# Kernel tuning notes

Measured on AMD Instinct MI355X. Metric: run time of the kernel, lower is better.

The kernel has to match this reference:

```python
"""Hybrid autoregressive decoder trunk: 4 interleaved post-norm (DeepNorm) layers.

Layer i uses token mixer (i mod 3): 0 = RetNet multi-scale retention (chunkwise recurrent),
1 = sliding-window GQA with attention sinks and a shared T5 relative-position bias,
2 = RWKV-7 time mixing. Every layer is followed by a gated MLP with a causal depthwise
conv (width 3) between up-projection and activation, then a gated per-layer input embedding.

Inputs:  x (BATCH, SEQ, D_MODEL) float32, p (DEPTH, BATCH, SEQ, PLE_DIM) float32, weights.
Output:  (BATCH, SEQ, D_MODEL).
"""
import jax
import jax.numpy as jnp
from jax import lax
import numpy as np

D_MODEL = 2048
BATCH = 2
SEQ = 8192
DEPTH = 4

N_MIXERS = 3
N_RET_LAYERS = (DEPTH + 2) // 3
N_SWA_LAYERS = (DEPTH + 1) // 3
N_RWKV_LAYERS = DEPTH // 3

RET_HEADS = 8
RET_QK_DIM = D_MODEL // RET_HEADS
RET_V_DIM = 2 * D_MODEL // RET_HEADS
RET_CHUNK = 128
RET_GN_EPS = 1e-5
ROPE_BASE = 10000.0

SWA_HEAD_DIM = 64
SWA_Q_HEADS = D_MODEL // SWA_HEAD_DIM
SWA_KV_HEADS = SWA_Q_HEADS // 8
SWA_WINDOW = 128
SWA_BLOCK = SWA_WINDOW
REL_BUCKETS = 32
REL_MAX_DIST = SWA_WINDOW
NEG_INF = -1e30

RWKV_HEAD_DIM = 64
RWKV_HEADS = D_MODEL // RWKV_HEAD_DIM
RWKV_DECAY_LORA = 96
RWKV_AAA_LORA = 96
RWKV_GATE_LORA = 256
RWKV_GN_EPS = 64e-5

D_FF = 5504
CONV_WIDTH = 3

PLE_DIM = 256

LN_EPS = 1e-5
DEEPNORM_ALPHA = (2.0 * DEPTH) ** 0.25
DEEPNORM_BETA = (8.0 * DEPTH) ** -0.25


def _layer_norm(x, gain, bias):
    xf = x.astype(jnp.float32)
    mu = jnp.mean(xf, axis=-1, keepdims=True)
    var = jnp.mean(jnp.square(xf - mu), axis=-1, keepdims=True)
    return ((xf - mu) * lax.rsqrt(var + LN_EPS)).astype(x.dtype) * gain + bias


def _head_norm(x, gain, bias, eps):
    xf = x.astype(jnp.float32)
    mu = jnp.mean(xf, axis=-1, keepdims=True)
    var = jnp.mean(jnp.square(xf - mu), axis=-1, keepdims=True)
    y = (xf - mu) * lax.rsqrt(var + eps) * gain.astype(jnp.float32)
    if bias is not None:
        y = y + bias.astype(jnp.float32)
    return y


def _rotary(x, pos):
    d = x.shape[-1]
    inv = 1.0 / (ROPE_BASE ** (jnp.arange(0, d, 2, dtype=jnp.float32) / d))
    ang = pos.astype(jnp.float32)[:, None] * inv[None, :]
    cos = jnp.cos(ang)[None, :, None, :].astype(x.dtype)
    sin = jnp.sin(ang)[None, :, None, :].astype(x.dtype)
    x1, x2 = x[..., : d // 2], x[..., d // 2:]
    return jnp.concatenate([x1 * cos - x2 * sin, x1 * sin + x2 * cos], axis=-1)


def _retention(x, w_in, gn_gain, w_out):
    """RetNet multi-scale retention, chunkwise recurrent form. x (B,S,D) -> (B,S,D)."""
    B, S, _ = x.shape
    H, dk, dv, C = RET_HEADS, RET_QK_DIM, RET_V_DIM, RET_CHUNK
    N = S // C
    proj = x @ w_in
    q, k, v, g = jnp.split(proj, [H * dk, 2 * H * dk, 2 * H * dk + H * dv], axis=-1)
    pos = jnp.arange(S)
    q = _rotary(q.reshape(B, S, H, dk), pos)
    k = _rotary(k.reshape(B, S, H, dk), pos) * (dk ** -0.5)
    v = v.reshape(B, S, H, dv)

    log_gamma = jnp.log(1.0 - 2.0 ** (-5.0 - jnp.arange(H, dtype=jnp.float32)))
    idx = jnp.arange(C, dtype=jnp.float32)
    diff = idx[:, None] - idx[None, :]
    decay_mask = jnp.where(diff >= 0, jnp.exp(log_gamma[:, None, None] * jnp.maximum(diff, 0.0)), 0.0)
    q_decay = jnp.exp(log_gamma[None, :] * (idx[:, None] + 1.0))
    k_decay = jnp.exp(log_gamma[None, :] * (C - 1.0 - idx[:, None]))
    chunk_decay = jnp.exp(log_gamma * C)

    qc = q.reshape(B, N, C, H, dk)
    kc = k.reshape(B, N, C, H, dk)
    vc = v.reshape(B, N, C, H, dv)
    scores = jnp.einsum('bnihd,bnjhd->bnhij', qc, kc) * decay_mask.astype(x.dtype)
    inner = jnp.einsum('bnhij,bnjhe->bnihe', scores, vc)

    def step(R, inp):
        q_n, k_n, v_n = inp
        cross = jnp.einsum('bihd,bhde->bihe', q_n, R) * q_decay[None, :, :, None]
        R = R * chunk_decay[None, :, None, None] + jnp.einsum(
            'bjhd,bjhe->bhde', k_n * k_decay[None, :, :, None], v_n)
        return R, cross

    R0 = jnp.zeros((B, H, dk, dv), jnp.float32)
    to_chunks = lambda t: jnp.transpose(t, (1, 0, 2, 3, 4))
    _, cross = lax.scan(step, R0, (to_chunks(qc), to_chunks(kc), to_chunks(vc)))
    cross = jnp.transpose(cross, (1, 0, 2, 3, 4))

    o = (inner + cross).reshape(B, S, H, dv)
    o = _head_norm(o, gn_gain.reshape(H, dv), None, RET_GN_EPS).astype(x.dtype)
    o = jax.nn.silu(g) * o.reshape(B, S, H * dv)
    return o @ w_out


def _t5_buckets(dist):
    n = np.maximum(dist, 0)
    max_exact = REL_BUCKETS // 2
    large = max_exact + (np.log(np.maximum(n, 1) / max_exact) / np.log(REL_MAX_DIST / max_exact)
                         * (REL_BUCKETS - max_exact)).astype(np.int32)
    large = np.minimum(large, REL_BUCKETS - 1)
    return np.where(n < max_exact, n, large).astype(np.int32)


def _swa_attention(x, w_qkv, sinks, w_out, rel_bias):
    """Sliding-window GQA (window 128) with per-head sinks and T5 bias, banded blocks."""
    B, S, _ = x.shape
    Hq, Hkv, hd, C = SWA_Q_HEADS, SWA_KV_HEADS, SWA_HEAD_DIM, SWA_BLOCK
    G = Hq // Hkv
    N = S // C
    qkv = x @ w_qkv
    q, k, v = jnp.split(qkv, [Hq * hd, (Hq + Hkv) * hd], axis=-1)
    q = q.reshape(B, N, C, Hkv, G, hd) * (hd ** -0.5)
    k = k.reshape(B, N, C, Hkv, hd)
    v = v.reshape(B, N, C, Hkv, hd)

    def with_prev(t):
        prev = jnp.pad(t, ((0, 0), (1, 0), (0, 0), (0, 0), (0, 0)))[:, :-1]
        return jnp.concatenate([prev, t], axis=2)

    kb, vb = with_prev(k), with_prev(v)

    qi = np.arange(C)[:, None]
    kj = np.arange(2 * C)[None, :]
    dist = qi + C - kj
    in_window = jnp.asarray((dist >= 0) & (dist < SWA_WINDOW))
    not_pad = (jnp.arange(N)[:, None, None] > 0) | jnp.asarray(kj >= C)[None]
    valid = in_window[None] & not_pad
    bias = rel_bias[_t5_buckets(dist)]
    bias = jnp.transpose(bias, (2, 0, 1)).reshape(Hkv, G, C, 2 * C).astype(jnp.float32)

    scores = jnp.einsum('bnihgd,bnjhd->bnhgij', q, kb).astype(jnp.float32) + bias[None, None]
    scores = jnp.where(valid[None, :, None, None], scores, NEG_INF)
    sink = sinks.reshape(Hkv, G).astype(jnp.float32)[None, None, :, :, None, None]
    m = jnp.maximum(jnp.max(scores, axis=-1, keepdims=True), sink)
    pexp = jnp.exp(scores - m)
    denom = jnp.sum(pexp, axis=-1, keepdims=True) + jnp.exp(sink - m)
    probs = (pexp / denom).astype(x.dtype)
    o = jnp.einsum('bnhgij,bnjhd->bnihgd', probs, vb).reshape(B, S, Hq * hd)
    return o @ w_out


def _rwkv7_time_mix(x, mix, w_rkv, w0, w1, w2, a0, a1, a2, g1, g2, k_k, k_a, r_k,
                    gn_gain, gn_bias, w_out):
    """RWKV-7 time mixing: data-dependent decay, DPLR vector-valued state update."""
    B, S, D = x.shape
    H, hd = RWKV_HEADS, RWKV_HEAD_DIM
    x_prev = jnp.pad(x, ((0, 0), (1, 0), (0, 0)))[:, :-1]
    xx = x_prev - x
    xr, xw, xk, xv, xa, xg = [x + xx * mix[i] for i in range(6)]
    r, k, v = jnp.einsum('tbsd,tde->tbse', jnp.stack([xr, xk, xv]), w_rkv)
    log_w = -jax.nn.softplus(-(w0 + jnp.tanh(xw @ w1) @ w2)) - 0.5
    decay = jnp.exp(-jnp.exp(log_w.astype(jnp.float32)))
    a = jax.nn.sigmoid(a0 + (xa @ a1) @ a2)
    g = jax.nn.sigmoid(xg @ g1) @ g2
    kk = (k * k_k).reshape(B, S, H, hd).astype(jnp.float32)
    kk = kk / jnp.maximum(jnp.sqrt(jnp.sum(kk * kk, axis=-1, keepdims=True)), 1e-12)
    k = k * (1.0 + (a - 1.0) * k_a)

    heads = lambda t: t.reshape(B, S, H, hd).astype(jnp.float32)
    r_h, k_h, v_h, a_h, w_h = heads(r), heads(k), heads(v), heads(a), heads(decay)
    a_vec = -kk
    b_vec = kk * a_h

    def step(state, inp):
        r_t, w_t, k_t, v_t, av_t, bv_t = inp
        sa = jnp.einsum('bhvk,bhk->bhv', state, av_t)
        state = (state * w_t[:, :, None, :] + sa[..., None] * bv_t[:, :, None, :]
                 + v_t[..., None] * k_t[:, :, None, :])
        y_t = jnp.einsum('bhvk,bhk->bhv', state, r_t)
        return state, y_t

    to_time = lambda t: jnp.transpose(t, (1, 0, 2, 3))
    S0 = jnp.zeros((B, H, hd, hd), jnp.float32)
    _, y = lax.scan(step, S0, (to_time(r_h), to_time(w_h), to_time(k_h), to_time(v_h),
                               to_time(a_vec), to_time(b_vec)))
    y = jnp.transpose(y, (1, 0, 2, 3))
    y = _head_norm(y, gn_gain.reshape(H, hd), gn_bias.reshape(H, hd), RWKV_GN_EPS)
    bonus = jnp.sum(r_h * k_h * r_k.astype(jnp.float32), axis=-1, keepdims=True) * v_h
    y = (y + bonus).reshape(B, S, D).astype(x.dtype) * g
    return y @ w_out


def _conv_ffn(x, w_up, conv_w, conv_b, w_down):
    """Gated MLP with causal depthwise conv (width 3) over positions before the activation."""
    S = x.shape[1]
    h = x @ w_up
    hp = jnp.pad(h, ((0, 0), (CONV_WIDTH - 1, 0), (0, 0)))
    hc = conv_b + hp[:, CONV_WIDTH - 1:] * conv_w[CONV_WIDTH - 1]
    for tap in range(CONV_WIDTH - 1):
        hc = hc + hp[:, tap:tap + S] * conv_w[tap]
    u, gate = jnp.split(hc, 2, axis=-1)
    return (jax.nn.silu(gate) * u) @ w_down


def setup_inputs(seed: int = 0) -> dict:
    key = jax.random.key(seed)
    ks = iter(jax.random.split(key, 48))
    nrm = lambda shape: jax.random.normal(next(ks), shape, jnp.float32)
    dense = lambda shape, fan_in, scale=1.0: nrm(shape) * (fan_in ** -0.5) * scale
    D, F = D_MODEL, D_FF
    ret_in_cols = 2 * RET_HEADS * RET_QK_DIM + 2 * RET_HEADS * RET_V_DIM
    swa_in_cols = (SWA_Q_HEADS + 2 * SWA_KV_HEADS) * SWA_HEAD_DIM
    nr, ns, nw = N_RET_LAYERS, N_SWA_LAYERS, N_RWKV_LAYERS
    return {
        'x': nrm((BATCH, SEQ, D)),
        'p': nrm((DEPTH, BATCH, SEQ, PLE_DIM)),
        'ln_gain': 1.0 + 0.02 * nrm((DEPTH, 2, D)),
        'ln_bias': 0.02 * nrm((DEPTH, 2, D)),
        'ret_w_in': dense((nr, D, ret_in_cols), D),
        'ret_gn_gain': 1.0 + 0.02 * nrm((nr, RET_HEADS * RET_V_DIM)),
        'ret_w_out': dense((nr, RET_HEADS * RET_V_DIM, D), RET_HEADS * RET_V_DIM, DEEPNORM_BETA),
        'swa_w_qkv': dense((ns, D, swa_in_cols), D),
        'swa_sinks': nrm((ns, SWA_Q_HEADS)),
        'swa_w_out': dense((ns, SWA_Q_HEADS * SWA_HEAD_DIM, D), SWA_Q_HEADS * SWA_HEAD_DIM, DEEPNORM_BETA),
        'rel_bias': 0.5 * nrm((REL_BUCKETS, SWA_Q_HEADS)),
        'rwkv_mix': jax.random.uniform(next(ks), (nw, 6, D), jnp.float32),
        'rwkv_w_rkv': dense((nw, 3, D, D), D),
        'rwkv_w0': 0.5 * nrm((nw, D)) - 0.5,
        'rwkv_w1': dense((nw, D, RWKV_DECAY_LORA), D),
        'rwkv_w2': dense((nw, RWKV_DECAY_LORA, D), RWKV_DECAY_LORA, 0.5),
        'rwkv_a0': 0.1 * nrm((nw, D)),
        'rwkv_a1': dense((nw, D, RWKV_AAA_LORA), D),
        'rwkv_a2': dense((nw, RWKV_AAA_LORA, D), RWKV_AAA_LORA, 0.5),
        'rwkv_g1': dense((nw, D, RWKV_GATE_LORA), D),
        'rwkv_g2': dense((nw, RWKV_GATE_LORA, D), RWKV_GATE_LORA),
        'rwkv_k_k': 0.85 + 0.05 * nrm((nw, D)),
        'rwkv_k_a': 1.0 + 0.05 * nrm((nw, D)),
        'rwkv_r_k': 0.1 * nrm((nw, RWKV_HEADS, RWKV_HEAD_DIM)),
        'rwkv_gn_gain': 1.0 + 0.02 * nrm((nw, D)),
        'rwkv_gn_bias': 0.02 * nrm((nw, D)),
        'rwkv_w_out': dense((nw, D, D), D, DEEPNORM_BETA),
        'ffn_w_up': dense((DEPTH, D, 2 * F), D),
        'ffn_conv_w': 0.5 * nrm((DEPTH, CONV_WIDTH, 2 * F)),
        'ffn_conv_b': 0.02 * nrm((DEPTH, 2 * F)),
        'ffn_w_down': dense((DEPTH, F, D), F, DEEPNORM_BETA),
        'ple_w_proj': dense((DEPTH, PLE_DIM, D), PLE_DIM, 0.5),
        'ple_w_gate': dense((DEPTH, D, D), D),
    }


def reference(x, p, ln_gain, ln_bias, ret_w_in, ret_gn_gain, ret_w_out,
              swa_w_qkv, swa_sinks, swa_w_out, rel_bias,
              rwkv_mix, rwkv_w_rkv, rwkv_w0, rwkv_w1, rwkv_w2, rwkv_a0, rwkv_a1, rwkv_a2,
              rwkv_g1, rwkv_g2, rwkv_k_k, rwkv_k_a, rwkv_r_k, rwkv_gn_gain, rwkv_gn_bias, rwkv_w_out,
              ffn_w_up, ffn_conv_w, ffn_conv_b, ffn_w_down, ple_w_proj, ple_w_gate):
    for i in range(DEPTH):
        kind, j = i % N_MIXERS, i // N_MIXERS
        if kind == 0:
            mixed = _retention(x, ret_w_in[j], ret_gn_gain[j], ret_w_out[j])
        elif kind == 1:
            mixed = _swa_attention(x, swa_w_qkv[j], swa_sinks[j], swa_w_out[j], rel_bias)
        else:
            mixed = _rwkv7_time_mix(x, rwkv_mix[j], rwkv_w_rkv[j], rwkv_w0[j], rwkv_w1[j], rwkv_w2[j],
                                    rwkv_a0[j], rwkv_a1[j], rwkv_a2[j], rwkv_g1[j], rwkv_g2[j],
                                    rwkv_k_k[j], rwkv_k_a[j], rwkv_r_k[j], rwkv_gn_gain[j],
                                    rwkv_gn_bias[j], rwkv_w_out[j])
        x = _layer_norm(DEEPNORM_ALPHA * x + mixed, ln_gain[i, 0], ln_bias[i, 0])
        ffn = _conv_ffn(x, ffn_w_up[i], ffn_conv_w[i], ffn_conv_b[i], ffn_w_down[i])
        x = _layer_norm(DEEPNORM_ALPHA * x + ffn, ln_gain[i, 1], ln_bias[i, 1])
        x = x + (p[i] @ ple_w_proj[i]) * jax.nn.sigmoid(x @ ple_w_gate[i])
    return x
```

## Files before the change

### kernel.hip

```cpp
#include <hip/hip_runtime.h>
#include <cstdio>
#include <cstdint>
#include <cstddef>

#define LAS __attribute__((address_space(3)))
#define GAS __attribute__((address_space(1)))
#define DI __device__ __forceinline__
typedef _Float16 h16;
typedef _Float16 h16x8 __attribute__((ext_vector_type(8)));
typedef _Float16 h16x4 __attribute__((ext_vector_type(4)));
typedef _Float16 h16x2 __attribute__((ext_vector_type(2)));
typedef float f32x4 __attribute__((ext_vector_type(4)));
typedef float f32x2 __attribute__((ext_vector_type(2)));
typedef unsigned u32x4 __attribute__((ext_vector_type(4)));
typedef unsigned u32x2 __attribute__((ext_vector_type(2)));

#ifndef SKIPMASK
#define SKIPMASK 0
#endif
#ifndef PROBE_PH
#define PROBE_PH 11
#endif
#ifndef PROBE_N
#define PROBE_N 4
#endif
#ifndef PROBE_VAR
#define PROBE_VAR 0
#endif
#ifndef ONE_LAUNCH
#define ONE_LAUNCH 1
#endif

constexpr int SEQ = 8192, M = 16384, D = 2048, DFF = 5504, DFF2 = 11008, NWAVES = 8, NTHR = 512;
constexpr float ALPHA = 1.681792830507429f;
constexpr float LN_EPS = 1e-5f;

constexpr size_t MiB = 1u << 20;
constexpr size_t WS_CTL = 0, CTL_ZERO_BYTES = 1 * MiB;
constexpr size_t WS_COS = 1 * MiB, WS_SIN = 5 * MiB;
constexpr size_t WS_PH = 17 * MiB;
constexpr size_t WS_WMIX = 25 * MiB;
constexpr size_t WS_WCOM = 97 * MiB;
constexpr size_t WS_XF = 171 * MiB;
constexpr size_t WS_YF = 299 * MiB;
constexpr size_t WS_XH0 = 427 * MiB, WS_XH1 = 491 * MiB;
constexpr size_t WS_OV = 555 * MiB;
constexpr size_t WS_END = 1376 * MiB;
constexpr size_t W_RETA = 0, W_RETB = 32 * MiB, W_OUT = 56 * MiB;
constexpr size_t W_SWAQKV = 0;
constexpr size_t W_RW1 = 0, W_RW2 = 27 * MiB;
constexpr size_t W_UP = 0, W_DOWN = 43 * MiB, W_PP = 65 * MiB, W_GATE = 66 * MiB;
constexpr size_t OV_Q = 0, OV_K = 64 * MiB, OV_SG = 128 * MiB, OV_KT = 256 * MiB, OV_VT = 320 * MiB, OV_RALL = 448 * MiB;
constexpr size_t OV_QKV = 0, OV_SWAO = 128 * MiB;
constexpr size_t OV_LX = 0  , OV_RKV = 400 * MiB  , OV_MID = 592 * MiB  , OV_WAG = 616 * MiB  ;
constexpr size_t OV_HALO = 0  , OV_PP = 16 * MiB  , OV_ACT = 344 * MiB  ;
static_assert(OV_WAG + 192 * MiB <= WS_END - WS_OV && OV_RALL + 256 * MiB <= WS_END - WS_OV && OV_ACT + 172 * MiB <= WS_END - WS_OV, "overlay");

constexpr int LDS_BYTES = 155648;
constexpr int MISC_OFF = 151552;

DI unsigned pkh(float a, float b) { f32x2 v = {a, b}; h16x2 h = __builtin_convertvector(v, h16x2); return __builtin_bit_cast(unsigned, h); }
DI u32x2 pk4(f32x4 v) { u32x2 r; r.x = pkh(v[0], v[1]); r.y = pkh(v[2], v[3]); return r; }
DI u32x4 pk8(f32x4 a, f32x4 b) { u32x4 r; r.x = pkh(a[0], a[1]); r.y = pkh(a[2], a[3]); r.z = pkh(b[0], b[1]); r.w = pkh(b[2], b[3]); return r; }
DI int lane_id() { unsigned m = ~0u; asm volatile("" : "+s"(m)); int l = (int)__builtin_amdgcn_mbcnt_hi(m, __builtin_amdgcn_mbcnt_lo(m, 0u)); asm volatile("" : "+v"(l)); return l; }
DI float shfl_idx(float v, int src) { return __builtin_bit_cast(float, __builtin_amdgcn_ds_bpermute(src << 2, __builtin_bit_cast(int, v))); }
DI float shfl_xor_(float v, int o, int lane) { return shfl_idx(v, lane ^ o); }
DI float wave_sum(float v, int lane) {
#pragma unroll
    for (int o = 1; o < 64; o <<= 1) v += shfl_xor_(v, o, lane);
    return v;
}
DI float wave_max(float v, int lane) {
#pragma unroll
    for (int o = 1; o < 64; o <<= 1) v = fmaxf(v, shfl_xor_(v, o, lane));
    return v;
}
DI float sigmoidf_(float x) { return __builtin_amdgcn_rcpf(1.0f + __expf(-x)); }
__constant__ float L2GAMMA[8] = {-0.04580368961312479f, -0.02272007650008353f, -0.011315313227834146f, -0.005646563141142063f, -0.0028205190623786626f, -0.0014095702546713536f, -0.0007046129765893727f, -0.0003522634716290214f};
DI float log2gamma(int h) { return L2GAMMA[h]; }
DI f32x4 zero4() { float a, b, c, d; asm volatile("v_mov_b32 %0, 0\n\tv_mov_b32 %1, 0\n\tv_mov_b32 %2, 0\n\tv_mov_b32 %3, 0" : "=v"(a), "=v"(b), "=v"(c), "=v"(d)); return (f32x4){a, b, c, d}; }

namespace pg8 {
constexpr int BM = 256, BK = 64, HALF = 128, HTB = HALF * BK * 2, STAGE_BYTES = 8 * HTB, NXCD = 8, WGM = 8;
__host__ __device__ __forceinline__ int lds_byte(int r, int c) { const int st = (r >> 4) * 2 + (c >> 5), rr = r & 15, cc = c & 31, ob = rr * 64 + cc * 2; return st * 1024 + (ob ^ (((ob >> 9) & 1) << 5)); }
__host__ __device__ __forceinline__ void stage_rc(int b, int& R, int& C) { const int st = b / 1024, sb = b % 1024, swz = sb ^ (((sb >> 9) & 1) << 5); R = (st >> 1) * 16 + swz / 64; C = (st & 1) * 32 + (swz % 64) / 2; }
__host__ __device__ __forceinline__ int perm32(int rho) { const int n = rho >> 4, i = rho & 15; return 8 * (i >> 2) + 4 * n + (i & 3); }
struct Unit { int pm, pn; };
struct Gemm { const h16* A; const h16* Bt; int M, N, K, lda, ldb; };
struct StaticOrder {
    int nM, nN, nwg, G, c;
    __host__ __device__ void init(int M_, int N_, int G_, int c_) { nM = M_ / BM; nN = N_ / BM; nwg = nM * nN; G = G_; c = c_; }
    __host__ __device__ bool next(int i, Unit& u) const {
        const long L = (long)i * G + c; if (L >= nwg) return false;
        int wgid = (int)L; { const int q = nwg / NXCD, r = nwg % NXCD, xcd = wgid % NXCD, off = wgid / NXCD; wgid = (xcd < r ? xcd * (q + 1) : r * (q + 1) + (xcd - r) * q) + off; }
        const int nig = WGM * nN, gid = wgid / nig, fm = gid * WGM, gsz = (nM - fm) < WGM ? (nM - fm) : WGM;
        u.pm = fm + ((wgid % nig) % gsz); u.pn = (wgid % nig) / gsz; return true;
    }
};
template <class Epi, bool ALIGN_EPI = true>
__device__ __forceinline__ void gemm_phase(LAS unsigned char* lds, const Gemm g, const StaticOrder& S, const Epi& E, int wave0) {
    int wid = wave0; asm volatile("" : "+s"(wid));
    const int lane = lane_id();
    const int tid = wid * 64 + lane, wr = wid >> 2, wc = wid & 3, fr = lane & 15, fq = lane >> 4;
    int K = g.K; asm volatile("" : "+s"(K)); const int nt = K / BK;
    unsigned voffA[2], voffB[2];
#pragma unroll
    for (int i = 0; i < 2; ++i) { int R, C; stage_rc(tid * 16 + i * 8192, R, C); const int Rb = Epi::PERM ? ((R & ~31) + perm32(R & 31)) : R;
        const int Ra = Epi::ROWPERM ? ((R & ~63) + 4 * (R & 15) + ((R >> 4) & 3)) : R;
        voffA[i] = (unsigned)(Ra * g.lda + C) * 2u; voffB[i] = (unsigned)(Rb * g.ldb + C) * 2u; }
    const size_t kstep = (size_t)(BK * 2);
    const size_t hstepA = (size_t)HALF * g.lda * 2, hstepB = (size_t)HALF * g.ldb * 2;
    const size_t tstepA = 2 * hstepA, tstepB = 2 * hstepB;
    const unsigned ldsw = (unsigned)wid * 1024u;
    const int aoff = lds_byte(wr * 64 + fr, fq * 8), boff = lds_byte(wc * 32 + fr, fq * 8);
#define PG8_SA(b, h) (((b) * 2 + (h)) * HTB)
#define PG8_SB(b, h) ((4 + (b) * 2 + (h)) * HTB)
#define PG8_STAGE(bufoff, gbase, voff) do { _Pragma("unroll") for (int _i = 0; _i < 2; ++_i) \
        __builtin_amdgcn_global_load_lds((const unsigned*)((const char*)(gbase) + (voff)[_i]), (LAS unsigned*)(lds + (bufoff) + ldsw + _i * 8192), 16, 0, 0); } while (0)
#define PG8_LDA(dst, b, h) do { _Pragma("unroll") for (int m = 0; m < 4; ++m) _Pragma("unroll") for (int k = 0; k < 2; ++k) dst[m][k] = *(const LAS h16x8*)(lds + PG8_SA(b, h) + aoff + m * 2048 + k * 1024); } while (0)
#define PG8_LDB(dst, b, h) do { _Pragma("unroll") for (int n = 0; n < 2; ++n) _Pragma("unroll") for (int k = 0; k < 2; ++k) dst[n][k] = *(const LAS h16x8*)(lds + PG8_SB(b, h) + boff + n * 2048 + k * 1024); } while (0)
#define PG8_MMA(ai, bj, At, Bt) do { __builtin_amdgcn_s_setprio(1); _Pragma("unroll") for (int m = 0; m < 4; ++m) _Pragma("unroll") for (int n = 0; n < 2; ++n) _Pragma("unroll") for (int k = 0; k < 2; ++k) \
        acc[ai][bj][m][n] = __builtin_amdgcn_mfma_f32_16x16x32_f16(Bt[n][k], At[m][k], acc[ai][bj][m][n], 0, 0, 0); __builtin_amdgcn_s_setprio(0); } while (0)
#define PG8_WAIT_V(n) asm volatile("s_waitcnt vmcnt(" #n ")" ::: "memory")
#define PG8_WAIT_L(n) asm volatile("s_waitcnt lgkmcnt(" #n ")" ::: "memory")
#define PG8_BAR __builtin_amdgcn_s_barrier()
#define PG8_SCHED __builtin_amdgcn_sched_barrier(0)
    Unit cur, nxt; int ui = 0;
    if (!S.next(0, cur)) return;
    f32x4 acc[2][2][4][2];
#pragma unroll
    for (int a = 0; a < 2; ++a)
#pragma unroll
        for (int b = 0; b < 2; ++b)
#pragma unroll
            for (int m = 0; m < 4; ++m)
#pragma unroll
                for (int n = 0; n < 2; ++n) acc[a][b][m][n] = zero4();
    h16x8 At[4][2], B0[2][2], B1[2][2];
    const char* cA = (const char*)g.A + E.a_off(cur) + (size_t)cur.pm * tstepA; const char* cB = (const char*)g.Bt + (size_t)cur.pn * tstepB;
    PG8_STAGE(PG8_SB(0, 0), cB, voffB); PG8_STAGE(PG8_SB(0, 1), cB + hstepB, voffB); PG8_STAGE(PG8_SA(0, 0), cA, voffA); PG8_STAGE(PG8_SA(0, 1), cA + hstepA, voffA);
    if (wr == 1) PG8_BAR;
    PG8_WAIT_V(2); PG8_BAR;
    PG8_STAGE(PG8_SB(1, 0), cB + kstep, voffB); PG8_STAGE(PG8_SA(1, 0), cA + kstep, voffA); PG8_STAGE(PG8_SB(1, 1), cB + hstepB + kstep, voffB);
    PG8_WAIT_V(6); PG8_BAR;
    for (;;) {
        const bool has_next = S.next(ui + 1, nxt);
        E.pre(lds, cur, ui, wid);
        const char* nA = has_next ? (const char*)g.A + E.a_off(nxt) + (size_t)nxt.pm * tstepA : cA; const char* nB = has_next ? (const char*)g.Bt + (size_t)nxt.pn * tstepB : cB;
        for (int t = 0; t < nt; t += 2) {
            const bool last = (t == nt - 2);
            const char* a1 = cA + (size_t)(t + 1) * kstep;
            const char* a2 = last ? nA : cA + (size_t)(t + 2) * kstep; const char* b2 = last ? nB : cB + (size_t)(t + 2) * kstep;
            const char* a3 = a2 + kstep; const char* b3 = b2 + kstep;
            PG8_LDB(B0, 0, 0); PG8_LDB(B1, 0, 1); PG8_SCHED; PG8_LDA(At, 0, 0); PG8_STAGE(PG8_SA(1, 1), a1 + hstepA, voffA);
            PG8_WAIT_V(8); PG8_WAIT_L(0); PG8_BAR; PG8_MMA(0, 0, At, B0); PG8_MMA(0, 1, At, B1); PG8_BAR; PG8_SCHED;
            PG8_LDA(At, 0, 1); PG8_STAGE(PG8_SB(0, 0), b2, voffB); PG8_STAGE(PG8_SB(0, 1), b2 + hstepB, voffB); PG8_STAGE(PG8_SA(0, 0), a2, voffA);
            PG8_WAIT_V(8); PG8_WAIT_L(0); PG8_BAR; PG8_MMA(1, 0, At, B0); PG8_MMA(1, 1, At, B1); PG8_BAR; PG8_SCHED;
            PG8_LDB(B0, 1, 0); PG8_LDB(B1, 1, 1); PG8_SCHED; PG8_LDA(At, 1, 0); PG8_STAGE(PG8_SA(0, 1), a2 + hstepA, voffA);
            PG8_WAIT_V(8); PG8_WAIT_L(0); PG8_BAR; PG8_MMA(0, 0, At, B0); PG8_MMA(0, 1, At, B1); PG8_BAR; PG8_SCHED;
            PG8_LDA(At, 1, 1); PG8_STAGE(PG8_SB(1, 0), b3, voffB); PG8_STAGE(PG8_SB(1, 1), b3 + hstepB, voffB); PG8_STAGE(PG8_SA(1, 0), a3, voffA);
            PG8_WAIT_V(8); PG8_WAIT_L(0); PG8_BAR; PG8_MMA(1, 0, At, B0); PG8_MMA(1, 1, At, B1); PG8_BAR; PG8_SCHED;
        }
        if constexpr (ALIGN_EPI) { if (wr == 0) PG8_BAR; }
        { const int l2_ = lane_id(); int fr_ = l2_ & 15, fq_ = l2_ >> 4, wr_ = wr, wc_ = wc; asm volatile("" : "+v"(fr_), "+v"(fq_), "+s"(wr_), "+s"(wc_)); E(acc, cur, ui, wr_, wc_, fr_, fq_); }
        if (!has_next) break;
#pragma unroll
        for (int a = 0; a < 2; ++a)
#pragma unroll
            for (int b = 0; b < 2; ++b)
#pragma unroll
                for (int m = 0; m < 4; ++m)
#pragma unroll
                    for (int n = 0; n < 2; ++n) acc[a][b][m][n] = zero4();
        cur = nxt; cA = nA; cB = nB; ++ui;
        if constexpr (ALIGN_EPI) { if (wr == 1) PG8_BAR; }
    }
    PG8_WAIT_V(0);
    if constexpr (!ALIGN_EPI) { if (wr == 0) PG8_BAR; }
    PG8_BAR;
#undef PG8_SA
#undef PG8_SB
#undef PG8_STAGE
#undef PG8_LDA
#undef PG8_LDB
#undef PG8_MMA
#undef PG8_WAIT_V
#undef PG8_WAIT_L
#undef PG8_BAR
#undef PG8_SCHED
}
}
using pg8::Unit; using pg8::Gemm; using pg8::StaticOrder; using pg8::gemm_phase;
typedef const f32x4 (&AccRef)[2][2][4][2];

struct EpiRes {
    static constexpr bool PERM = true; static constexpr bool ROWPERM = false;
    const h16* res; h16* out;
    DI size_t a_off(const Unit&) const { return 0; }
    DI void pre(LAS unsigned char*, const Unit&, int, int) const {}
    DI void operator()(AccRef acc, const Unit& u, int ui, int wr, int wc, int fr, int fq) const {
        const int row0 = u.pm * 256 + wr * 64 + fr, col0 = u.pn * 256 + wc * 32 + 8 * fq;
        h16x8 r8[2][4][2];
#pragma unroll
        for (int ai = 0; ai < 2; ++ai)
#pragma unroll
            for (int m = 0; m < 4; ++m)
#pragma unroll
                for (int bj = 0; bj < 2; ++bj) r8[ai][m][bj] = *(const h16x8*)(res + (size_t)(row0 + ai * 128 + m * 16) * D + col0 + bj * 128);
#pragma unroll
        for (int ai = 0; ai < 2; ++ai)
#pragma unroll
            for (int m = 0; m < 4; ++m)
#pragma unroll
                for (int bj = 0; bj < 2; ++bj) { f32x4 a, b;
#pragma unroll
                    for (int j = 0; j < 4; ++j) { a[j] = (float)r8[ai][m][bj][j] * ALPHA + acc[ai][bj][m][0][j]; b[j] = (float)r8[ai][m][bj][4 + j] * ALPHA + acc[ai][bj][m][1][j]; }
                    *(u32x4*)(out + (size_t)(row0 + ai * 128 + m * 16) * D + col0 + bj * 128) = pk8(a, b); }
    }
};
struct EpiH16 {
    static constexpr bool PERM = true; static constexpr bool ROWPERM = false;
    h16* O; int ldc; int scale_cols; float scale;
    DI size_t a_off(const Unit&) const { return 0; }
    DI void pre(LAS unsigned char*, const Unit&, int, int) const {}
    DI void operator()(AccRef acc, const Unit& u, int ui, int wr, int wc, int fr, int fq) const {
        const int row0 = u.pm * 256 + wr * 64 + fr, col0 = u.pn * 256 + wc * 32 + 8 * fq;
        const float s = (u.pn * 256 < scale_cols) ? scale : 1.0f;
#pragma unroll
        for (int ai = 0; ai < 2; ++ai)
#pragma unroll
            for (int m = 0; m < 4; ++m) { h16* rowp = O + (size_t)(row0 + ai * 128 + m * 16) * ldc + col0;
#pragma unroll
                for (int bj = 0; bj < 2; ++bj) *(u32x4*)(rowp + bj * 128) = pk8(acc[ai][bj][m][0] * s, acc[ai][bj][m][1] * s); }
    }
};
struct EpiRetA {
    static constexpr bool PERM = true; static constexpr bool ROWPERM = false;
    h16 *Q, *Kb, *SG; const float *cosT, *sinT; h16* KT;
    DI size_t a_off(const Unit&) const { return 0; }
    DI void pre(LAS unsigned char*, const Unit&, int, int) const {}
    DI void operator()(AccRef acc, const Unit& u, int ui, int wr, int wc, int fr, int fq) const {
        const int row0 = u.pm * 256 + wr * 64 + fr, cb = wc * 32 + 8 * fq;
        if (u.pn < 16) {
            h16* dst = (u.pn < 8 ? Q : Kb) + (u.pn & 7) * 256 + cb; const float sc = u.pn < 8 ? 1.0f : 0.0625f;
#pragma unroll
            for (int ai = 0; ai < 2; ++ai) {
                f32x4 tc0[4], tc1[4], ts0[4], ts1[4];
#pragma unroll
                for (int m = 0; m < 4; ++m) { const int pos = (row0 + ai * 128 + m * 16) & (SEQ - 1);
                    tc0[m] = *(const f32x4*)(cosT + pos * 128 + cb); tc1[m] = *(const f32x4*)(cosT + pos * 128 + cb + 4); ts0[m] = *(const f32x4*)(sinT + pos * 128 + cb); ts1[m] = *(const f32x4*)(sinT + pos * 128 + cb + 4); }
#pragma unroll
                for (int m = 0; m < 4; ++m) { const int row = row0 + ai * 128 + m * 16, pos = row & (SEQ - 1);
                    const f32x4 c0 = tc0[m], c1 = tc1[m], s0 = ts0[m], s1 = ts1[m];
                    const f32x4 x1a = acc[ai][0][m][0], x1b = acc[ai][0][m][1], x2a = acc[ai][1][m][0], x2b = acc[ai][1][m][1];
                    const f32x4 o1a = (x1a * c0 - x2a * s0) * sc, o1b = (x1b * c1 - x2b * s1) * sc, o2a = (x1a * s0 + x2a * c0) * sc, o2b = (x1b * s1 + x2b * c1) * sc;
                    *(u32x4*)(dst + (size_t)row * D) = pk8(o1a, o1b);
                    *(u32x4*)(dst + (size_t)row * D + 128) = pk8(o2a, o2b);
                    if (u.pn >= 8) {
                        const float f = __builtin_amdgcn_exp2f((float)(127 - (pos & 127)) * log2gamma(u.pn & 7));
                        h16* kt = KT + (size_t)((u.pn & 7) * 256 + cb) * M + row;
#pragma unroll
                        for (int j = 0; j < 4; ++j) { kt[(size_t)j * M] = (h16)(o1a[j] * f); kt[(size_t)(4 + j) * M] = (h16)(o1b[j] * f); kt[(size_t)(128 + j) * M] = (h16)(o2a[j] * f); kt[(size_t)(132 + j) * M] = (h16)(o2b[j] * f); }
                    } }
            }
        } else {
            h16* dst = SG + (u.pn - 16) * 256 + cb;
#pragma unroll
            for (int ai = 0; ai < 2; ++ai)
#pragma unroll
                for (int m = 0; m < 4; ++m) { const int row = row0 + ai * 128 + m * 16;
#pragma unroll
                    for (int bj = 0; bj < 2; ++bj) { f32x4 a = acc[ai][bj][m][0], b = acc[ai][bj][m][1];
#pragma unroll
                        for (int j = 0; j < 4; ++j) { a[j] = a[j] * sigmoidf_(a[j]); b[j] = b[j] * sigmoidf_(b[j]); }
                        *(u32x4*)(dst + (size_t)row * 4096 + bj * 128) = pk8(a, b); } }
        }
    }
};
struct EpiRetB {
    static constexpr bool PERM = true; static constexpr bool ROWPERM = false;
    h16* VT;
    DI size_t a_off(const Unit&) const { return 0; }
    DI void pre(LAS unsigned char*, const Unit&, int, int) const {}
    DI void operator()(AccRef acc, const Unit& u, int ui, int wr, int wc, int fr, int fq) const {
        const int tokb = u.pn * 256 + wc * 32 + 8 * fq;
#pragma unroll
        for (int ai = 0; ai < 2; ++ai)
#pragma unroll
            for (int m = 0; m < 4; ++m) { const int f = u.pm * 256 + ai * 128 + wr * 64 + m * 16 + fr;
#pragma unroll
                for (int bj = 0; bj < 2; ++bj) *(u32x4*)(VT + (size_t)f * M + tokb + bj * 128) = pk8(acc[ai][bj][m][0], acc[ai][bj][m][1]); }
    }
};
struct EpiRw1 {
    static constexpr bool PERM = true; static constexpr bool ROWPERM = false;
    h16 *RKV, *MID;
    DI size_t a_off(const Unit& u) const { return (size_t)(u.pn < 24 ? u.pn >> 3 : u.pn - 21) * ((size_t)M * D * 2); }
    DI void pre(LAS unsigned char*, const Unit&, int, int) const {}
    DI void operator()(AccRef acc, const Unit& u, int ui, int wr, int wc, int fr, int fq) const {
        const int row0 = u.pm * 256 + wr * 64 + fr, cb = wc * 32 + 8 * fq;
        if (u.pn < 24) {
            h16* dst = RKV + (size_t)(u.pn >> 3) * ((size_t)M * D) + (u.pn & 7) * 256 + cb;
#pragma unroll
            for (int ai = 0; ai < 2; ++ai)
#pragma unroll
                for (int m = 0; m < 4; ++m)
#pragma unroll
                    for (int bj = 0; bj < 2; ++bj) *(u32x4*)(dst + (size_t)(row0 + ai * 128 + m * 16) * D + bj * 128) = pk8(acc[ai][bj][m][0], acc[ai][bj][m][1]);
        } else {
            const int t = u.pn - 24; h16* dst = MID + (size_t)t * ((size_t)M * 256) + cb;
#pragma unroll
            for (int ai = 0; ai < 2; ++ai)
#pragma unroll
                for (int m = 0; m < 4; ++m)
#pragma unroll
                    for (int bj = 0; bj < 2; ++bj) { f32x4 a = acc[ai][bj][m][0], b = acc[ai][bj][m][1];
#pragma unroll
                        for (int j = 0; j < 4; ++j) { if (t == 0) { a[j] = 1.0f - 2.0f * __builtin_amdgcn_rcpf(1.0f + __expf(2.0f * a[j])); b[j] = 1.0f - 2.0f * __builtin_amdgcn_rcpf(1.0f + __expf(2.0f * b[j])); }     else if (t == 2) { a[j] = sigmoidf_(a[j]); b[j] = sigmoidf_(b[j]); } }
                        *(u32x4*)(dst + (size_t)(row0 + ai * 128 + m * 16) * 256 + bj * 128) = pk8(a, b); }
        }
    }
};
DI float decay_of(float z) { return __expf(-0.6065306597126334f * sigmoidf_(z)); }
struct EpiRw2 {
    static constexpr bool PERM = true; static constexpr bool ROWPERM = false;
    h16* WAG; const float *w0, *a0;
    DI size_t a_off(const Unit& u) const { return (size_t)(u.pn >> 3) * ((size_t)M * 256 * 2); }
    DI void pre(LAS unsigned char*, const Unit&, int, int) const {}
    template <int T> DI void body(AccRef acc, h16* dst, const float* bias, int row0) const {
#pragma unroll
        for (int bj = 0; bj < 2; ++bj) { f32x4 ba, bb;
            if (T != 2) { ba = *(const f32x4*)(bias + bj * 128); bb = *(const f32x4*)(bias + bj * 128 + 4); }
#pragma unroll
            for (int ai = 0; ai < 2; ++ai)
#pragma unroll
                for (int m = 0; m < 4; ++m) { f32x4 a = acc[ai][bj][m][0], b = acc[ai][bj][m][1]; if (T != 2) { a = a + ba; b = b + bb; }
#pragma unroll
                    for (int j = 0; j < 4; ++j) { if (T == 0) { a[j] = decay_of(a[j]); b[j] = decay_of(b[j]); } else if (T == 1) { a[j] = sigmoidf_(a[j]); b[j] = sigmoidf_(b[j]); } }
                    *(u32x4*)(dst + (size_t)(row0 + ai * 128 + m * 16) * D + bj * 128) = pk8(a, b); } }
    }
    DI void operator()(AccRef acc, const Unit& u, int ui, int wr, int wc, int fr, int fq) const {
        const int row0 = u.pm * 256 + wr * 64 + fr, t = u.pn >> 3, colb = (u.pn & 7) * 256 + wc * 32 + 8 * fq;
        h16* dst = WAG + (size_t)t * ((size_t)M * D) + colb;
        if (t == 0) body<0>(acc, dst, w0 + colb, row0);
        else if (t == 1) body<1>(acc, dst, a0 + colb, row0);
        else body<2>(acc, dst, w0, row0);
    }
};
struct EpiPle {
    static constexpr bool PERM = true; static constexpr bool ROWPERM = false;
    const h16* x2; const h16* pp; float* outf; h16* xh;
    DI size_t a_off(const Unit&) const { return 0; }
    DI void pre(LAS unsigned char*, const Unit&, int, int) const {}
    DI void operator()(AccRef acc, const Unit& u, int ui, int wr, int wc, int fr, int fq) const {
        const int row0 = u.pm * 256 + wr * 64 + fr, col0 = u.pn * 256 + wc * 32 + 8 * fq;
#pragma unroll
        for (int ai = 0; ai < 2; ++ai) {
            h16x8 x8[4][2], p8[4][2];
#pragma unroll
            for (int m = 0; m < 4; ++m)
#pragma unroll
                for (int bj = 0; bj < 2; ++bj) { const size_t o = (size_t)(row0 + ai * 128 + m * 16) * D + col0 + bj * 128; x8[m][bj] = *(const h16x8*)(x2 + o); p8[m][bj] = *(const h16x8*)(pp + o); }
#pragma unroll
            for (int m = 0; m < 4; ++m)
#pragma unroll
                for (int bj = 0; bj < 2; ++bj) { const size_t o = (size_t)(row0 + ai * 128 + m * 16) * D + col0 + bj * 128; f32x4 a, b;
#pragma unroll
                    for (int j = 0; j < 4; ++j) { a[j] = (float)x8[m][bj][j] + (float)p8[m][bj][j] * sigmoidf_(acc[ai][bj][m][0][j]); b[j] = (float)x8[m][bj][4 + j] + (float)p8[m][bj][4 + j] * sigmoidf_(acc[ai][bj][m][1][j]); }
                    if (xh) *(u32x4*)(xh + o) = pk8(a, b); else { *(f32x4*)(outf + o) = a; *(f32x4*)(outf + o + 4) = b; } }
        }
    }
};
DI float row_shr1f(float old, float x) { return __builtin_bit_cast(float, __builtin_amdgcn_update_dpp(__builtin_bit_cast(int, old), __builtin_bit_cast(int, x), 0x111, 0xF, 0xF, false)); }
DI f32x4 row_shr1(f32x4 old, f32x4 v) {
    const float o0 = old[0], o1 = old[1], o2 = old[2], o3 = old[3], a0 = v[0], a1 = v[1], a2 = v[2], a3 = v[3];
    return (f32x4){row_shr1f(o0, a0), row_shr1f(o1, a1), row_shr1f(o2, a2), row_shr1f(o3, a3)}; }
constexpr int EU_WOFF = 139264;
template <bool TRIV> struct EpiUpT {
    static constexpr bool PERM = true; static constexpr bool ROWPERM = true;
    h16* ACT; float* HL; const float* cw; const float* cb; LAS float* hl;
    DI size_t a_off(const Unit&) const { return 0; }
    DI void pre(LAS unsigned char* lds, const Unit& u, int ui, int wid) const {
        if (wid < 4) { const int lane = lane_id(); const float* src = (wid < 3 ? cw + (size_t)wid * DFF2 : cb) + u.pn * 128 + (lane < 32 ? lane * 4 : DFF + (lane - 32) * 4);
            __builtin_amdgcn_global_load_lds((const unsigned*)src, (LAS unsigned*)(lds + EU_WOFF + (ui & 1) * 4096 + wid * 1024), 16, 0, 0); }
    }
    DI void operator()(AccRef acc, const Unit& u, int ui, int wr, int wc, int fr, int fq) const {
        const int cbase = wc * 32 + 8 * fq;
        if constexpr (TRIV) {
#pragma unroll
            for (int n = 0; n < 2; ++n) { const int cu = u.pn * 128 + cbase + 4 * n;
#pragma unroll
                for (int ai = 0; ai < 2; ++ai)
#pragma unroll
                    for (int m = 0; m < 4; ++m) *(u32x2*)(ACT + (size_t)(u.pm * 256 + ai * 128 + wr * 64 + m * 16 + fr) * DFF + cu) = pk4(acc[ai][0][m][n] * acc[ai][1][m][n]); }
            return;
        }
        if (fr == 15) {
#pragma unroll
            for (int ai = 0; ai < 2; ++ai)
#pragma unroll
                for (int bj = 0; bj < 2; ++bj)
#pragma unroll
                    for (int n = 0; n < 2; ++n) { LAS float* hp = hl + ((2 * ai + wr) * 2) * 256 + bj * 128 + cbase + 4 * n; *(LAS f32x4*)hp = acc[ai][bj][2][n]; *(LAS f32x4*)(hp + 256) = acc[ai][bj][3][n]; }
            if (wr == 1) {
#pragma unroll
                for (int bj = 0; bj < 2; ++bj)
#pragma unroll
                    for (int n = 0; n < 2; ++n) { float* gp = HL + (size_t)(u.pm * 4) * DFF2 + u.pn * 256 + bj * 128 + cbase + 4 * n; *(f32x4*)gp = acc[1][bj][2][n]; *(f32x4*)(gp + DFF2) = acc[1][bj][3][n]; }
            }
        }
        if (fr == 0 && wr == 0) {
#pragma unroll
            for (int bj = 0; bj < 2; ++bj)
#pragma unroll
                for (int n = 0; n < 2; ++n) { float* gp = HL + (size_t)(u.pm * 4 + 2) * DFF2 + u.pn * 256 + bj * 128 + cbase + 4 * n; *(f32x4*)gp = acc[0][bj][0][n]; *(f32x4*)(gp + DFF2) = acc[0][bj][1][n]; }
        }
        asm volatile("s_waitcnt lgkmcnt(0)" ::: "memory"); __builtin_amdgcn_s_barrier(); asm volatile("" ::: "memory");
        const LAS unsigned char* lds_ = (const LAS unsigned char*)hl - 131072;
#pragma unroll
        for (int ai = 0; ai < 2; ++ai) {
            const int blk = 2 * ai + wr;
            h16* arow = ACT + (size_t)(u.pm * 256 + ai * 128 + wr * 64 + 4 * fr) * DFF + u.pn * 128 + cbase;
            u32x2 P0[4];
#pragma unroll
            for (int n = 0; n < 2; ++n) {
                const LAS float* wl = (const LAS float*)(lds_ + EU_WOFF + (ui & 1) * 4096) + cbase + 4 * n;
                const LAS float* hp = hl + ((blk - 1) * 2) * 256 + cbase + 4 * n;
                f32x4 hu[4];
                {   const f32x4 w0 = *(const LAS f32x4*)wl, w1 = *(const LAS f32x4*)(wl + 256), w2 = *(const LAS f32x4*)(wl + 512), bb = *(const LAS f32x4*)(wl + 768);
                    f32x4 H1 = zero4(), H2 = zero4();
                    if (blk > 0) { H2 = *(const LAS f32x4*)hp; H1 = *(const LAS f32x4*)(hp + 256); }
                    const f32x4 c0 = acc[ai][0][0][n], c1 = acc[ai][0][1][n], c2 = acc[ai][0][2][n], c3 = acc[ai][0][3][n];
                    const f32x4 S3 = row_shr1(H1, c3), S2 = row_shr1(H2, c2);
                    hu[0] = bb + w2 * c0 + w1 * S3 + w0 * S2; hu[1] = bb + w2 * c1 + w1 * c0 + w0 * S3; hu[2] = bb + w2 * c2 + w1 * c1 + w0 * c0; hu[3] = bb + w2 * c3 + w1 * c2 + w0 * c1; }
                {   const f32x4 w0 = *(const LAS f32x4*)(wl + 128), w1 = *(const LAS f32x4*)(wl + 384), w2 = *(const LAS f32x4*)(wl + 640), bb = *(const LAS f32x4*)(wl + 896);
                    f32x4 H1 = zero4(), H2 = zero4();
                    if (blk > 0) { H2 = *(const LAS f32x4*)(hp + 128); H1 = *(const LAS f32x4*)(hp + 256 + 128); }
                    const f32x4 c0 = acc[ai][1][0][n], c1 = acc[ai][1][1][n], c2 = acc[ai][1][2][n], c3 = acc[ai][1][3][n];
                    const f32x4 S3 = row_shr1(H1, c3), S2 = row_shr1(H2, c2);
                    f32x4 hg[4];
                    hg[0] = bb + w2 * c0 + w1 * S3 + w0 * S2; hg[1] = bb + w2 * c1 + w1 * c0 + w0 * S3; hg[2] = bb + w2 * c2 + w1 * c1 + w0 * c0; hg[3] = bb + w2 * c3 + w1 * c2 + w0 * c1;
#pragma unroll
                    for (int m = 0; m < 4; ++m) { f32x4 o;
#pragma unroll
                        for (int j = 0; j < 4; ++j) o[j] = hg[m][j] * sigmoidf_(hg[m][j]) * hu[m][j];
                        const u32x2 pk_ = pk4(o); if (n == 0) P0[m] = pk_; else *(u32x4*)(arow + (size_t)m * DFF) = (u32x4){P0[m].x, P0[m].y, pk_.x, pk_.y}; } }
            }
        }
    }
};
using EpiUp = EpiUpT<false>;
DI void ffn_fixup(const float* HL, const float* cw, const float* cb, h16* ACT, int gtid, int NT) {
    for (int i = gtid; i < 64 * 2 * (DFF / 4); i += NT) { const int q = i % (DFF / 4), r = (i / (DFF / 4)) & 1, pm = i / (2 * (DFF / 4));
        if ((pm & 31) == 0) continue;
        const int c = 4 * q, hc = 256 * (c >> 7) + (c & 127);
        const float* cur = HL + (size_t)(pm * 4 + 2 + r) * DFF2 + hc; const float* m1 = r ? HL + (size_t)(pm * 4 + 2) * DFF2 + hc : HL + (size_t)((pm - 1) * 4 + 1) * DFF2 + hc;
        const float* m2 = r ? HL + (size_t)((pm - 1) * 4 + 1) * DFF2 + hc : HL + (size_t)((pm - 1) * 4) * DFF2 + hc;
        const f32x4 hu = *(const f32x4*)(cb + c) + *(const f32x4*)(cw + 2 * DFF2 + c) * *(const f32x4*)cur + *(const f32x4*)(cw + DFF2 + c) * *(const f32x4*)m1 + *(const f32x4*)(cw + c) * *(const f32x4*)m2;
        const int g = DFF + c;
        const f32x4 hg = *(const f32x4*)(cb + g) + *(const f32x4*)(cw + 2 * DFF2 + g) * *(const f32x4*)(cur + 128) + *(const f32x4*)(cw + DFF2 + g) * *(const f32x4*)(m1 + 128) + *(const f32x4*)(cw + g) * *(const f32x4*)(m2 + 128);
        f32x4 o;
#pragma unroll
        for (int j = 0; j < 4; ++j) o[j] = hg[j] * sigmoidf_(hg[j]) * hu[j];
        *(u32x2*)(ACT + (size_t)(pm * 256 + r) * DFF + c) = pk4(o); }
}

#define XB_TMO      128
#define XB_XCNT(j)  (256  + 64 * (j))
#define XB_XSUB(j)  (1280 + 64 * (j))
#define XB_XGEN(j)  (2304 + 64 * (j))
#define XB_TOP      3328
#define XB_TOPGEN   3392
#define XCD_BAR_WORDS 3456
#define XB_SPIN_CAP (1u << 18)
__device__ __forceinline__ unsigned xb_ld(unsigned* p)              { return __hip_atomic_load(p, __ATOMIC_RELAXED, __HIP_MEMORY_SCOPE_AGENT); }
__device__ __forceinline__ unsigned xb_add(unsigned* p, unsigned v) { return __hip_atomic_fetch_add(p, v, __ATOMIC_RELAXED, __HIP_MEMORY_SCOPE_AGENT); }
__device__ __forceinline__ unsigned xb_xcc_id() { return (unsigned)__builtin_amdgcn_s_getreg((3 << 11) | 20) & 0xFu; }
#define XB_SPIN(cond, bar) do { unsigned _sp = 0; while (cond) { __builtin_amdgcn_s_sleep(1); \
    if ((++_sp & 255u) == 0u) { if (xb_ld(&(bar)[XB_TMO])) break; if (_sp > XB_SPIN_CAP) { atomicAdd(&(bar)[XB_TMO], 1u); break; } } } } while (0)
struct XcdBarrier { unsigned* bar; unsigned x; volatile LAS unsigned* st; };
__device__ __forceinline__ XcdBarrier xcd_barrier_post(unsigned* bar, volatile LAS unsigned* st) {
    XcdBarrier b; b.bar = bar; b.x = xb_xcc_id(); b.st = st;
    if (threadIdx.x == 0) (void)xb_add(&bar[XB_XCNT(b.x)], 1u);
    return b;
}
__device__ __forceinline__ void xcd_barrier_complete(unsigned* bar, unsigned x, unsigned& nloc, unsigned& nx) {
    const unsigned G = gridDim.x * gridDim.y * gridDim.z;
    unsigned sum, cnt, mine, sp = 0u;
    for (;;) {
        sum = 0u; cnt = 0u; mine = 0u;
#pragma unroll
        for (unsigned j = 0; j < 16; ++j) { const unsigned c = xb_ld(&bar[XB_XCNT(j)]); sum += c; cnt += (c > 0u) ? 1u : 0u; mine = (j == x) ? c : mine; }
        if (sum == G) break;
        __builtin_amdgcn_s_sleep(1);
        if ((++sp & 255u) == 0u) { if (xb_ld(&bar[XB_TMO])) break; if (sp > XB_SPIN_CAP) { atomicAdd(&bar[XB_TMO], 1u); break; } }
    }
    nloc = mine > 0u ? mine : 1u; nx = cnt > 0u ? cnt : 1u;
}
__device__ __forceinline__ void xcd_barrier(const XcdBarrier& b, int wave0) {
    asm volatile("s_waitcnt vmcnt(0)" ::: "memory");
    __syncthreads();
    if (wave0 == 0 && lane_id() == 0) {
        unsigned* bar = b.bar;
        __builtin_amdgcn_s_waitcnt(0);
        unsigned nloc = b.st[0], nx = b.st[1];
        if (nloc == 0u) { xcd_barrier_complete(bar, b.x, nloc, nx); b.st[0] = nloc; b.st[1] = nx; }
        const unsigned old = xb_add(&bar[XB_XSUB(b.x)], 1u);
        const unsigned gen = old / nloc;
        if (old + 1u == (gen + 1u) * nloc) {
            __builtin_amdgcn_fence(__ATOMIC_RELEASE, "agent");
            asm volatile("s_waitcnt vmcnt(0)" ::: "memory");
            const unsigned og = xb_add(&bar[XB_TOP], 1u);
            const unsigned tg = og / nx;
            if (og + 1u == (tg + 1u) * nx) xb_add(&bar[XB_TOPGEN], 1u);
            else XB_SPIN(xb_ld(&bar[XB_TOPGEN]) == tg, bar);
            __builtin_amdgcn_fence(__ATOMIC_ACQUIRE, "agent");
            xb_add(&bar[XB_XGEN(b.x)], 1u);
            asm volatile("s_waitcnt vmcnt(0)" ::: "memory");
        } else {
            XB_SPIN(xb_ld(&bar[XB_XGEN(b.x)]) == gen, bar);
            __builtin_amdgcn_fence(__ATOMIC_ACQUIRE, "agent");
            asm volatile("s_waitcnt vmcnt(0)" ::: "memory");
        }
    }
    __syncthreads();
}

__constant__ unsigned char T5_BUCKET[128] = {0, 1, 2, 3, 4, 5, 6, 7, 8, 9, 10, 11, 12, 13, 14, 15, 16, 16, 16, 17, 17, 18, 18, 18, 19, 19, 19, 20, 20, 20, 20, 21, 21, 21, 21, 22, 22, 22, 22, 22, 23, 23, 23, 23, 23, 23, 24, 24, 24, 24, 24, 24, 25, 25, 25, 25, 25, 25, 25, 26, 26, 26, 26, 26, 26, 26, 26, 27, 27, 27, 27, 27, 27, 27, 27, 27, 27, 28, 28, 28, 28, 28, 28, 28, 28, 28, 28, 29, 29, 29, 29, 29, 29, 29, 29, 29, 29, 29, 29, 30, 30, 30, 30, 30, 30, 30, 30, 30, 30, 30, 30, 30, 30, 31, 31, 31, 31, 31, 31, 31, 31, 31, 31, 31, 31, 31, 31, 31};

template <bool UPMAP = false>
DI void cvt_job(const float* W, int ldw, int K, int ncols, int col0, h16* WT, int ldt, int row0, LAS float* scr, int gw, int NGW, int lane) {
    const int nblk = ncols / 32, nitems = (K / 64) * nblk;
    for (int item = gw; item < nitems; item += NGW) {
        const int kb = item / nblk, nb = item % nblk, k0 = 64 * kb, n0 = 32 * nb;
        const int ns = UPMAP ? 32 * (((nb & 7) < 4) ? (nb >> 3) * 4 + (nb & 7) : 172 + (nb >> 3) * 4 + (nb & 7) - 4) : n0;
#pragma unroll 8
        for (int i = 0; i < 32; ++i) { const int kk = 2 * i + (lane >> 5); scr[kk * 33 + (lane & 31)] = W[(size_t)(k0 + kk) * ldw + col0 + ns + (lane & 31)]; }
        asm volatile("s_waitcnt lgkmcnt(0)" ::: "memory");
        const int c = lane & 7;
#pragma unroll
        for (int j = 0; j < 4; ++j) { const int n = (lane >> 3) + 8 * j; const LAS float* s = scr + (8 * c) * 33 + n;
            u32x4 o; o.x = pkh(s[0 * 33], s[1 * 33]); o.y = pkh(s[2 * 33], s[3 * 33]); o.z = pkh(s[4 * 33], s[5 * 33]); o.w = pkh(s[6 * 33], s[7 * 33]);
            *(u32x4*)(WT + (size_t)(row0 + n0 + n) * ldt + k0 + 8 * c) = o; }
        asm volatile("s_waitcnt lgkmcnt(0)" ::: "memory");
    }
}
DI void cvt_small(const float* W, int ldw, int Ksrc, int nrows, h16* WT, int ldt, int row0, int gtid, int NT) {
    for (int i = gtid; i < nrows * ldt; i += NT) { const int n = i / ldt, k = i % ldt; WT[(size_t)(row0 + n) * ldt + k] = (h16)(k < Ksrc ? W[(size_t)k * ldw + n] : 0.f); }
}
DI void zero_rows(h16* WT, int ldt, int row0, int nrows, int gtid, int NT) {
    for (int i = gtid; i < nrows * ldt / 8; i += NT) *(u32x4*)(WT + (size_t)row0 * ldt + (size_t)i * 8) = __builtin_bit_cast(u32x4, zero4());
}
DI void cvt_flat(const float* src, h16* dst, size_t n, int gtid, int NT) {
    for (size_t i = (size_t)gtid * 8; i < n; i += (size_t)NT * 8) { const f32x4 a = *(const f32x4*)(src + i), b = *(const f32x4*)(src + i + 4); *(u32x4*)(dst + i) = pk8(a, b); }
}
DI float dpp_rowsum16(float v) {
    v += __builtin_bit_cast(float, __builtin_amdgcn_update_dpp(0, __builtin_bit_cast(int, v), 0xB1, 0xF, 0xF, false));
    v += __builtin_bit_cast(float, __builtin_amdgcn_update_dpp(0, __builtin_bit_cast(int, v), 0x4E, 0xF, 0xF, false));
    v += __builtin_bit_cast(float, __builtin_amdgcn_update_dpp(0, __builtin_bit_cast(int, v), 0x141, 0xF, 0xF, false));
    v += __builtin_bit_cast(float, __builtin_amdgcn_update_dpp(0, __builtin_bit_cast(int, v), 0x140, 0xF, 0xF, false));
    return v;
}
DI float wave_sum_dpp(float v) { v = dpp_rowsum16(v); const int b = __builtin_bit_cast(int, v);
    return (__builtin_bit_cast(float, __builtin_amdgcn_readlane(b, 0)) + __builtin_bit_cast(float, __builtin_amdgcn_readlane(b, 16))) + (__builtin_bit_cast(float, __builtin_amdgcn_readlane(b, 32)) + __builtin_bit_cast(float, __builtin_amdgcn_readlane(b, 48))); }
DI void ln_rows(const h16* src, const float* gain, const float* bias, h16* dsth, int gw, int NGW, int lane) {
    for (int m0 = 2 * gw; m0 < M; m0 += 2 * NGW) {
        h16x8 raw[2][4];
#pragma unroll
        for (int r = 0; r < 2; ++r) { const h16x8* xr = (const h16x8*)(src + (size_t)(m0 + r) * D) + lane;
#pragma unroll
            for (int j = 0; j < 4; ++j) raw[r][j] = xr[64 * j]; }
#pragma unroll
        for (int r = 0; r < 2; ++r) { float v[4][8]; float sm = 0.f;
#pragma unroll
            for (int j = 0; j < 4; ++j)
#pragma unroll
                for (int e = 0; e < 8; ++e) { v[j][e] = (float)raw[r][j][e]; sm += v[j][e]; }
            const float mean = wave_sum_dpp(sm) * (1.f / D); float s2 = 0.f;
#pragma unroll
            for (int j = 0; j < 4; ++j)
#pragma unroll
                for (int e = 0; e < 8; ++e) { v[j][e] -= mean; s2 += v[j][e] * v[j][e]; }
            const float rstd = 1.0f / sqrtf(wave_sum_dpp(s2) * (1.f / D) + LN_EPS);
#pragma unroll
            for (int j = 0; j < 4; ++j) { const int c = 8 * lane + 512 * j; const f32x4 g0 = *(const f32x4*)(gain + c), g1 = *(const f32x4*)(gain + c + 4), b0 = *(const f32x4*)(bias + c), b1 = *(const f32x4*)(bias + c + 4); f32x4 o0, o1;
#pragma unroll
                for (int e = 0; e < 4; ++e) { o0[e] = v[j][e] * rstd * g0[e] + b0[e]; o1[e] = v[j][4 + e] * rstd * g1[e] + b1[e]; }
                *(u32x4*)(dsth + (size_t)(m0 + r) * D + c) = pk8(o0, o1); }
        }
    }
}

constexpr int RS_SLOT = 24576, RS_NS = 6, RS_D = 5;
DI void ret_scan(LAS unsigned char* lds, const h16* KT, const h16* VT, h16* RALL, int bid, int G, int wave, int lane) {
    for (int task = bid; task < 256; task += G) {
        const int bh = (task & 7) * 2 + (task >> 7), sub = (task >> 3) & 15, dkh = sub >> 3, dve = sub & 7, h = bh & 7, b = bh >> 3, r16 = lane & 15, q4 = lane >> 4;
        const float cd = __builtin_amdgcn_exp2f(128.0f * log2gamma(h));
        const int lrow = lane >> 3, lpc = lane & 7;
        __syncthreads();
#define RS_ISSUE(st_) do { const int step_ = (st_), slot_ = step_ % RS_NS; _Pragma("unroll") for (int ii_ = 0; ii_ < 3; ++ii_) { const int row = 8 * (3 * wave + ii_) + lrow, c = lpc ^ ((row >> 1) & 7); \
            const h16* g_ = (row < 128 ? KT + (size_t)(h * 256 + dkh * 128 + row) * M : VT + (size_t)(h * 512 + dve * 64 + (row - 128)) * M) + (size_t)b * SEQ + step_ * 64 + c * 8; \
            __builtin_amdgcn_global_load_lds((const unsigned*)g_, (LAS unsigned*)(lds + slot_ * RS_SLOT + (3 * wave + ii_) * 1024), 16, 0, 0); } } while (0)
        for (int i = 0; i < RS_D; ++i) RS_ISSUE(i);
        f32x4 acc[4];
#pragma unroll
        for (int c = 0; c < 4; ++c) acc[c] = zero4();
        for (int st = 0; st < 128; ++st) {
            asm volatile("s_waitcnt vmcnt(12)" ::: "memory");
            asm volatile("" ::: "memory"); __builtin_amdgcn_s_barrier(); asm volatile("" ::: "memory");
            RS_ISSUE(st + RS_D < 128 ? st + RS_D : 127);
            if ((st & 1) == 0) { h16* rdst = RALL + (((size_t)bh * 64 + (st >> 1)) * 512 + dve * 64) * 256 + dkh * 128 + wave * 16 + q4 * 4;
#pragma unroll
                for (int nt = 0; nt < 4; ++nt) { *(u32x2*)(rdst + (size_t)(nt * 16 + r16) * 256) = pk4(acc[nt]); acc[nt] = acc[nt] * cd; } }
            const LAS unsigned char* sl = lds + (st % RS_NS) * RS_SLOT;
#pragma unroll
            for (int ks = 0; ks < 2; ++ks) { const int ra = wave * 16 + r16, c = ks * 4 + q4;
                const h16x8 af = *(const LAS h16x8*)(sl + ra * 128 + ((c ^ ((ra >> 1) & 7)) << 4));
#pragma unroll
                for (int nt = 0; nt < 4; ++nt) { const int rb = 128 + nt * 16 + r16; const h16x8 bf = *(const LAS h16x8*)(sl + rb * 128 + ((c ^ ((rb >> 1) & 7)) << 4));
                    acc[nt] = __builtin_amdgcn_mfma_f32_16x16x32_f16(af, bf, acc[nt], 0, 0, 0); } }
        }
        asm volatile("s_waitcnt vmcnt(0)" ::: "memory");
#undef RS_ISSUE
    }
}

constexpr int R2_QP = 528, R2_PP = 272, R2_REG2 = 67584, R2_BCS = 16384, R2_NS = 5, R2_D = 4;
DI void ret_core(LAS unsigned char* lds, const h16* Qg, const h16* Kg, const h16* VT, const h16* RALL, const h16* SG, h16* OG, const float* gn, int bid, int G, int tid, int wave, int  ) {
    LAS float* ST1 = (LAS float*)(lds + R2_REG2); LAS float* ST2 = ST1 + 512;
    for (int unit = bid; unit < 1024; unit += G) {
        int fr, fq, wr, wc;
#define R2_FRESH do { asm volatile("" : "+v"(tid), "+s"(wave)); fr = tid & 15; fq = (tid >> 4) & 3; wr = wave >> 2; wc = wave & 3; } while (0)
        R2_FRESH;
        const int bh = unit >> 6, n = unit & 63, b = bh >> 3, h = bh & 7, tok0 = b * SEQ + n * 128;
        const float l2g = log2gamma(h);
        const h16* rsrc = RALL + ((size_t)bh * 64 + n) * 512 * 256;
#define R2_ISSUE(st_) do { const int step_ = (st_); _Pragma("unroll") for (int ii_ = 0; ii_ < 2; ++ii_) { const int row_ = 16 * (2 * wave + ii_) + ((tid & 63) >> 2), pc_ = (tid & 3) ^ ((row_ >> 2) & 3); \
            const h16* g_ = (step_ < 16) ? rsrc + (size_t)((step_ >> 3) * 256 + row_) * 256 + (step_ & 7) * 32 + pc_ * 8 : VT + (size_t)(h * 512 + ((step_ - 16) >> 2) * 256 + row_) * M + tok0 + ((step_ - 16) & 3) * 32 + pc_ * 8; \
            __builtin_amdgcn_global_load_lds((const unsigned*)g_, (LAS unsigned*)(lds + R2_REG2 + (step_ % R2_NS) * R2_BCS + (2 * wave + ii_) * 1024), 16, 0, 0); } } while (0)
#define R2_STEP(st_, ABASE, APITCH, KOFF, HH) do { \
            asm volatile("s_waitcnt vmcnt(6) lgkmcnt(0)" ::: "memory");                                     \
            asm volatile("" ::: "memory"); __builtin_amdgcn_s_barrier(); asm volatile("" ::: "memory");     \
            R2_FRESH; \
            h16x8 af_[4]; \
            _Pragma("unroll") for (int m = 0; m < 4; ++m) af_[m] = *(const LAS h16x8*)(lds + (ABASE) + (wr * 64 + m * 16 + fr) * (APITCH) + ((KOFF) + fq * 8) * 2); \
            _Pragma("unroll") for (int e = 0; e < 4; ++e) { const int rb_ = wc * 64 + e * 16 + fr; const h16x8 bfr_ = *(const LAS h16x8*)(lds + R2_REG2 + ((st_) % R2_NS) * R2_BCS + rb_ * 64 + ((fq ^ ((rb_ >> 2) & 3)) << 4)); \
                _Pragma("unroll") for (int m = 0; m < 4; ++m) acc[m][(HH) * 4 + e] = __builtin_amdgcn_mfma_f32_16x16x32_f16(bfr_, af_[m], acc[m][(HH) * 4 + e], 0, 0, 0); } } while (0)
        __syncthreads();
        {
            u32x4 tq[8];
#pragma unroll
            for (int it = 0; it < 8; ++it) { const int p = tid + 512 * it, row = p >> 5, c16 = p & 31; tq[it] = *(const u32x4*)(Qg + (size_t)(tok0 + row) * D + h * 256 + c16 * 8); }
#pragma unroll
            for (int it = 0; it < 8; ++it) { const int p = tid + 512 * it, row = p >> 5, c16 = p & 31; *(LAS u32x4*)(lds + row * R2_QP + c16 * 16) = tq[it]; }
        }
        asm volatile("s_waitcnt vmcnt(0) lgkmcnt(0)" ::: "memory");
#pragma unroll
        for (int i = 0; i < R2_D; ++i) R2_ISSUE(i);
        f32x4 acc[4][8];
#pragma unroll
        for (int m = 0; m < 4; ++m)
#pragma unroll
            for (int e = 0; e < 8; ++e) acc[m][e] = zero4();
#pragma unroll
        for (int st = 0; st < 16; ++st) {
            R2_STEP(st, 0, R2_QP, (st & 7) * 32, st >> 3);
            R2_ISSUE(st + R2_D < 16 ? st + R2_D : 15);
            if ((st & 7) == 7) {
#pragma unroll
                for (int m = 0; m < 4; ++m) { const float f = __builtin_amdgcn_exp2f((float)(wr * 64 + m * 16 + fr + 1) * l2g);
#pragma unroll
                    for (int e = 0; e < 4; ++e) acc[m][(st >> 3) * 4 + e] = acc[m][(st >> 3) * 4 + e] * f; }
            }
        }
        asm volatile("s_waitcnt vmcnt(0) lgkmcnt(0)" ::: "memory");
        asm volatile("" ::: "memory"); __builtin_amdgcn_s_barrier(); asm volatile("" ::: "memory");
        R2_FRESH;
        {
            u32x4 tk[8];
#pragma unroll
            for (int it = 0; it < 8; ++it) { const int p = tid + 512 * it, row = p >> 5, c16 = p & 31; tk[it] = *(const u32x4*)(Kg + (size_t)(tok0 + row) * D + h * 256 + c16 * 8); }
#pragma unroll
            for (int it = 0; it < 8; ++it) { const int p = tid + 512 * it, row = p >> 5, c16 = p & 31; *(LAS u32x4*)(lds + R2_REG2 + row * R2_QP + c16 * 16) = tk[it]; }
        }
        __syncthreads();
        R2_FRESH;
        {
            f32x4 sacc[4][2];
#pragma unroll
            for (int m = 0; m < 4; ++m) { sacc[m][0] = zero4(); sacc[m][1] = zero4(); }
#pragma unroll
            for (int ks = 0; ks < 8; ++ks) {
                h16x8 af[4];
#pragma unroll
                for (int m = 0; m < 4; ++m) af[m] = *(const LAS h16x8*)(lds + (wr * 64 + m * 16 + fr) * R2_QP + (ks * 32 + fq * 8) * 2);
#pragma unroll
                for (int n2 = 0; n2 < 2; ++n2) { const h16x8 bfr = *(const LAS h16x8*)(lds + R2_REG2 + (wc * 32 + n2 * 16 + fr) * R2_QP + (ks * 32 + fq * 8) * 2);
#pragma unroll
                    for (int m = 0; m < 4; ++m) sacc[m][n2] = __builtin_amdgcn_mfma_f32_16x16x32_f16(bfr, af[m], sacc[m][n2], 0, 0, 0); }
            }
            __syncthreads();
            R2_FRESH;
#pragma unroll
            for (int i = 0; i < R2_D; ++i) R2_ISSUE(16 + i);
#pragma unroll
            for (int m = 0; m < 4; ++m) { const int i = wr * 64 + m * 16 + fr;
#pragma unroll
                for (int n2 = 0; n2 < 2; ++n2) { const int j0 = wc * 32 + n2 * 16 + fq * 4; f32x4 pv;
#pragma unroll
                    for (int j = 0; j < 4; ++j) { const int dd = i - (j0 + j); pv[j] = dd >= 0 ? sacc[m][n2][j] * __builtin_amdgcn_exp2f((float)dd * l2g) : 0.f; }
                    *(LAS u32x2*)(lds + i * R2_PP + j0 * 2) = pk4(pv); } }
        }
#pragma unroll
        for (int st = 16; st < 24; ++st) {
            R2_STEP(st, 0, R2_PP, ((st - 16) & 3) * 32, (st - 16) >> 2);
            R2_ISSUE(st + R2_D < 24 ? st + R2_D : 23);
        }
        asm volatile("s_waitcnt vmcnt(0)" ::: "memory");
        __syncthreads();
        R2_FRESH;
        float mean[4], rstd[4];
#pragma unroll
        for (int m = 0; m < 4; ++m) { float sm = 0.f;
#pragma unroll
            for (int e = 0; e < 8; ++e) sm += (acc[m][e][0] + acc[m][e][1]) + (acc[m][e][2] + acc[m][e][3]);
            sm += shfl_xor_(sm, 16, tid & 63); sm += shfl_xor_(sm, 32, tid & 63);
            if (fq == 0) ST1[(wr * 64 + m * 16 + fr) * 4 + wc] = sm; }
        __syncthreads();
#pragma unroll
        for (int m = 0; m < 4; ++m) { const f32x4 t = *(const LAS f32x4*)(ST1 + (wr * 64 + m * 16 + fr) * 4); mean[m] = ((t[0] + t[1]) + (t[2] + t[3])) * (1.0f / 512.0f); float q = 0.f;
#pragma unroll
            for (int e = 0; e < 8; ++e) { const f32x4 d = acc[m][e] - mean[m]; q += (d[0] * d[0] + d[1] * d[1]) + (d[2] * d[2] + d[3] * d[3]); }
            q += shfl_xor_(q, 16, tid & 63); q += shfl_xor_(q, 32, tid & 63);
            if (fq == 0) ST2[(wr * 64 + m * 16 + fr) * 4 + wc] = q; }
        __syncthreads();
        R2_FRESH;
#pragma unroll
        for (int m = 0; m < 4; ++m) { const f32x4 t = *(const LAS f32x4*)(ST2 + (wr * 64 + m * 16 + fr) * 4); rstd[m] = 1.0f / sqrtf(((t[0] + t[1]) + (t[2] + t[3])) * (1.0f / 512.0f) + 1e-5f); }
#pragma unroll
        for (int m = 0; m < 4; ++m) { const size_t ro = (size_t)(tok0 + wr * 64 + m * 16 + fr) * 4096 + h * 512;
            f32x4 gg[8]; h16x4 s4[8];
#pragma unroll
            for (int e = 0; e < 8; ++e) { const int col = (e >> 2) * 256 + wc * 64 + (e & 3) * 16 + fq * 4; gg[e] = *(const f32x4*)(gn + h * 512 + col); s4[e] = *(const h16x4*)(SG + ro + col); }
#pragma unroll
            for (int e = 0; e < 8; ++e) { const int col = (e >> 2) * 256 + wc * 64 + (e & 3) * 16 + fq * 4; f32x4 o;
#pragma unroll
                for (int j = 0; j < 4; ++j) o[j] = (acc[m][e][j] - mean[m]) * rstd[m] * gg[e][j] * (float)s4[e][j];
                *(u32x2*)(OG + ro + col) = pk4(o); } }
    }
#undef R2_FRESH
#undef R2_ISSUE
#undef R2_STEP
}

typedef float f32x16 __attribute__((ext_vector_type(16)));
constexpr int SW_KP = 144, SW_VP = 528, SW_VOFF = 36864, SW_BOFF = 36864 + 33792;
DI void swa_attn(LAS unsigned char* lds, const h16* QKV, const float* sinks, const float* relb, h16* O, int bid, int G, int tid, int wave, int lane) {
    for (int unit = bid; unit < 512; unit += G) {
        const int hkv = unit & 3, n = (unit >> 2) & 63, b = unit >> 8;
        const int tokq = b * SEQ + n * 128, tokk = tokq - 128, tmin = b * SEQ;
        __syncthreads();
#pragma unroll
        for (int it = 0; it < 4; ++it) { const int p = tid + 512 * it, row = p >> 3, c = p & 7; int tk = tokk + row; tk = tk < tmin ? tmin : tk;
            *(LAS u32x4*)(lds + row * SW_KP + c * 16) = *(const u32x4*)(QKV + (size_t)tk * 2560 + 2048 + hkv * 64 + c * 8); }
#pragma unroll
        for (int it = 0; it < 4; ++it) { const int p = tid + 512 * it, key = p & 255, c = p >> 8; int tk = tokk + key; tk = tk < tmin ? tmin : tk;
            const h16x8 v = *(const h16x8*)(QKV + (size_t)tk * 2560 + 2304 + hkv * 64 + c * 8);
#pragma unroll
            for (int j = 0; j < 8; ++j) *(LAS h16*)(lds + SW_VOFF + (c * 8 + j) * SW_VP + key * 2) = v[j]; }
        for (int idx = tid; idx < 1024; idx += NTHR) ((LAS float*)(lds + SW_BOFF))[idx] = relb[(int)T5_BUCKET[idx & 127] * 32 + hkv * 8 + (idx >> 7)];
        __syncthreads();
        const int hq = hkv * 8 + wave, r = lane & 31, h = lane >> 5;
        const float sink = sinks[hq];
        const LAS float* btab = (const LAS float*)(lds + SW_BOFF) + wave * 128;
        for (int qt = 0; qt < 4; ++qt) {
            h16x8 qf[4];
#pragma unroll
            for (int ks = 0; ks < 4; ++ks) qf[ks] = *(const h16x8*)(QKV + (size_t)(tokq + 32 * qt + r) * 2560 + hq * 64 + 16 * ks + 8 * h);
            f32x16 sc[5];
#pragma unroll
            for (int t5 = 0; t5 < 5; ++t5) {
#pragma unroll
                for (int i4 = 0; i4 < 4; ++i4) { const f32x4 z = zero4(); sc[t5][4 * i4] = z[0]; sc[t5][4 * i4 + 1] = z[1]; sc[t5][4 * i4 + 2] = z[2]; sc[t5][4 * i4 + 3] = z[3]; }
#pragma unroll
                for (int ks = 0; ks < 4; ++ks) { const h16x8 kf = *(const LAS h16x8*)(lds + (32 * (qt + t5) + r) * SW_KP + (16 * ks + 8 * h) * 2);
                    sc[t5] = __builtin_amdgcn_mfma_f32_32x32x16_f16(kf, qf[ks], sc[t5], 0, 0, 0); }
            }
            float mx = sink;
#pragma unroll
            for (int t5 = 0; t5 < 5; ++t5)
#pragma unroll
                for (int i = 0; i < 16; ++i) { const int key = 32 * (qt + t5) + (i & 3) + 8 * (i >> 2) + 4 * h, dist = 128 + 32 * qt + r - key;
                    const bool valid = dist >= 0 && dist < 128 && (n > 0 || key >= 128);
                    const float v = valid ? sc[t5][i] + btab[dist & 127] : -1e30f; sc[t5][i] = v; mx = fmaxf(mx, v); }
            mx = fmaxf(mx, shfl_xor_(mx, 32, lane));
            float sum = 0.f;
#pragma unroll
            for (int t5 = 0; t5 < 5; ++t5)
#pragma unroll
                for (int i = 0; i < 16; ++i) { const float pe = __expf(sc[t5][i] - mx); sc[t5][i] = pe; sum += pe; }
            sum += shfl_xor_(sum, 32, lane);
            const float inv = 1.0f / (sum + __expf(sink - mx));
            f32x16 o[2];
#pragma unroll
            for (int i4 = 0; i4 < 4; ++i4) { const f32x4 z = zero4(), y = zero4(); o[0][4 * i4] = z[0]; o[0][4 * i4 + 1] = z[1]; o[0][4 * i4 + 2] = z[2]; o[0][4 * i4 + 3] = z[3]; o[1][4 * i4] = y[0]; o[1][4 * i4 + 1] = y[1]; o[1][4 * i4 + 2] = y[2]; o[1][4 * i4 + 3] = y[3]; }
#pragma unroll
            for (int t5 = 0; t5 < 5; ++t5)
#pragma unroll
                for (int st = 0; st < 2; ++st) {
                    u32x4 pw; pw.x = pkh(sc[t5][8 * st + 0], sc[t5][8 * st + 1]); pw.y = pkh(sc[t5][8 * st + 2], sc[t5][8 * st + 3]); pw.z = pkh(sc[t5][8 * st + 4], sc[t5][8 * st + 5]); pw.w = pkh(sc[t5][8 * st + 6], sc[t5][8 * st + 7]);
                    const h16x8 pb = __builtin_bit_cast(h16x8, pw);
#pragma unroll
                    for (int dt = 0; dt < 2; ++dt) { const LAS unsigned char* vp = lds + SW_VOFF + (32 * dt + r) * SW_VP + (32 * (qt + t5) + 16 * st + 4 * h) * 2;
                        u32x4 vw; const u32x2 lo = *(const LAS u32x2*)vp, hi = *(const LAS u32x2*)(vp + 16); vw.x = lo.x; vw.y = lo.y; vw.z = hi.x; vw.w = hi.y;
                        o[dt] = __builtin_amdgcn_mfma_f32_32x32x16_f16(__builtin_bit_cast(h16x8, vw), pb, o[dt], 0, 0, 0); }
                }
            h16* orow = O + (size_t)(tokq + 32 * qt + r) * D + hq * 64;
#pragma unroll
            for (int dt = 0; dt < 2; ++dt)
#pragma unroll
                for (int g4 = 0; g4 < 4; ++g4) { f32x4 ov = {o[dt][4 * g4] * inv, o[dt][4 * g4 + 1] * inv, o[dt][4 * g4 + 2] * inv, o[dt][4 * g4 + 3] * inv};
                    *(u32x2*)(orow + 32 * dt + 8 * g4 + 4 * h) = pk4(ov); }
        }
    }
}

DI void rwkv_prep(const h16* __restrict__ X, const float* __restrict__ mix, h16* __restrict__ LX, int gtid, int NT) {
    for (int i = gtid; i < M * (D / 8); i += NT) { const int m = i >> 8, c = (i & 255) * 8; const h16x8 xh = *(const h16x8*)(X + (size_t)m * D + c);
        h16x8 ph = {0, 0, 0, 0, 0, 0, 0, 0}; if ((m & (SEQ - 1)) != 0) ph = *(const h16x8*)(X + (size_t)(m - 1) * D + c);
        f32x4 x0, x1, d0, d1;
#pragma unroll
        for (int j = 0; j < 4; ++j) { x0[j] = (float)xh[j]; x1[j] = (float)xh[4 + j]; d0[j] = (float)ph[j] - x0[j]; d1[j] = (float)ph[4 + j] - x1[j]; }
#pragma unroll
        for (int s = 0; s < 6; ++s) { const int mr = (s == 0) ? 0 : (s == 1) ? 2 : (s == 2) ? 3 : (s == 3) ? 1 : s; const f32x4 m0 = *(const f32x4*)(mix + mr * D + c), m1 = *(const f32x4*)(mix + mr * D + c + 4);
            *(u32x4*)(LX + (size_t)s * M * D + (size_t)m * D + c) = pk8(x0 + d0 * m0, x1 + d1 * m1); } }
}
constexpr int CB_ATL = 0, CB_RLL = 2560, CB_TT = 5632, CB_BK = 6144, CB_Q16 = 10240, CB_BYTES = 10496;
DI float dpp_allreduce16(float v) {
    v += __builtin_bit_cast(float, __builtin_amdgcn_update_dpp(0, __builtin_bit_cast(int, v), 0xB1, 0xF, 0xF, false));
    v += __builtin_bit_cast(float, __builtin_amdgcn_update_dpp(0, __builtin_bit_cast(int, v), 0x4E, 0xF, 0xF, false));
    v += __builtin_bit_cast(float, __builtin_amdgcn_update_dpp(0, __builtin_bit_cast(int, v), 0x141, 0xF, 0xF, false));
    v += __builtin_bit_cast(float, __builtin_amdgcn_update_dpp(0, __builtin_bit_cast(int, v), 0x140, 0xF, 0xF, false));
    return v;
}
constexpr int CP_PITCH = 144, CP_WAVE_LDS = 2 * 32 * 144 + 1024;
DI void rwkv_cprep(LAS unsigned char* lds, const h16* __restrict__ RKV, const h16* __restrict__ WAG, const float* __restrict__ k_k, const float* __restrict__ k_a, const float* __restrict__ r_k, unsigned char* __restrict__ CBG, float* __restrict__ BON, int gw, int NGW, int wave, int lane) {
    LAS unsigned char* AR = lds + wave * CP_WAVE_LDS; LAS unsigned char* BKt = AR + 32 * CP_PITCH; LAS float* LAB = (LAS float*)(BKt + 32 * CP_PITCH);
    h16 lr[16], lk[16], lw[16], la[16], lwn[8]; float kkc = 0.f, kac = 0.f, rkc = 0.f;
#define CP_LOADS(u_) do { const int bh_ = (u_) >> 9, c_ = (u_) & 511, col_ = (bh_ & 31) * 64 + lane, m0_ = (bh_ >> 5) * SEQ + c_ * 16; kkc = k_k[col_]; kac = k_a[col_]; rkc = r_k[col_]; \
        _Pragma("unroll") for (int t = 0; t < 16; ++t) { const size_t o = (size_t)(m0_ + t) * D + col_; lr[t] = RKV[o]; lk[t] = RKV[(size_t)M * D + o]; lw[t] = WAG[o]; la[t] = WAG[(size_t)M * D + o]; } \
        _Pragma("unroll") for (int t = 0; t < 8; ++t) lwn[t] = (c_ < 511) ? WAG[(size_t)(m0_ + 16 + t) * D + col_] : (h16)1.0f;     \
    } while (0)
    if (gw < 64 * 512) CP_LOADS(gw);
    for (int unit = gw; unit < 64 * 512; unit += NGW) {
        const int bh = unit >> 9, c = unit & 511, b = bh >> 5, hd = bh & 31, m0 = b * SEQ + c * 16; (void)c;
        float av[16], bv[16], kv[16], rv[16], pv[16]; float p = 1.0f, bonv = 0.f;
#pragma unroll
        for (int t = 0; t < 16; ++t) {
            const float r = (float)lr[t], k = (float)lk[t], w = (float)lw[t], al = (float)la[t];
            const float kkv = k * kkc; const float nrm = sqrtf(wave_sum_dpp(kkv * kkv)); const float kkn = kkv * __builtin_amdgcn_rcpf(fmaxf(nrm, 1e-12f));
            const float kp = k * (1.0f + (al - 1.0f) * kac);
            const float bon = wave_sum_dpp(r * kp * rkc); bonv = (lane == t) ? bon : bonv;
            p *= w; av[t] = -kkn; bv[t] = kkn * al; kv[t] = kp; rv[t] = r; pv[t] = p; }
        if (lane < 16) BON[(size_t)(m0 + lane) * 32 + hd] = bonv;
        float p8n = 1.0f;
#pragma unroll
        for (int t = 0; t < 8; ++t) p8n *= (float)lwn[t];
        if (unit + NGW < 64 * 512) CP_LOADS(unit + NGW);
        const float inv8 = __builtin_amdgcn_rcpf(pv[7]), q16 = pv[15] * inv8 * p8n;
        const int pk_ = 32 * (lane >> 5) + 8 * ((lane >> 2) & 3) + 4 * ((lane >> 4) & 1) + (lane & 3);
        unsigned char* blk = CBG + (size_t)unit * CB_BYTES;
        h16* ATL = (h16*)(blk + CB_ATL); h16* RLL = (h16*)(blk + CB_RLL); h16* TT = (h16*)(blk + CB_TT); h16* BK = (h16*)(blk + CB_BK);
        float kh[16], bh_[16];
#pragma unroll
        for (int t = 0; t < 16; ++t) { const float qm = (t == 0) ? inv8 : pv[t - 1] * inv8, qt = pv[t] * inv8, iq = __builtin_amdgcn_rcpf(qt);
            const float At = av[t] * qm, Bt = bv[t] * iq, Kt = kv[t] * iq, Rt = rv[t] * qt;
            *(LAS h16*)(AR + t * CP_PITCH + pk_ * 2) = (h16)At; *(LAS h16*)(AR + (16 + t) * CP_PITCH + pk_ * 2) = (h16)Rt;
            *(LAS h16*)(BKt + t * CP_PITCH + pk_ * 2) = (h16)Bt; *(LAS h16*)(BKt + (16 + t) * CP_PITCH + pk_ * 2) = (h16)Kt;
            kh[t] = Kt * q16; bh_[t] = Bt * q16; }
#pragma unroll
        for (int i = 0; i < 2; ++i) { const int idx = lane + 64 * i, row = idx >> 3, seg = idx & 7;
            *(u32x4*)(ATL + row * 80 + seg * 8) = *(const LAS u32x4*)(AR + row * CP_PITCH + seg * 16); *(u32x4*)(RLL + row * 96 + seg * 8) = *(const LAS u32x4*)(AR + (16 + row) * CP_PITCH + seg * 16); }
        {
            u32x4 w0, w1, w2, w3;
            w0.x = pkh(kh[0], kh[1]); w0.y = pkh(kh[2], kh[3]); w0.z = pkh(kh[4], kh[5]); w0.w = pkh(kh[6], kh[7]); w1.x = pkh(kh[8], kh[9]); w1.y = pkh(kh[10], kh[11]); w1.z = pkh(kh[12], kh[13]); w1.w = pkh(kh[14], kh[15]);
            w2.x = pkh(bh_[0], bh_[1]); w2.y = pkh(bh_[2], bh_[3]); w2.z = pkh(bh_[4], bh_[5]); w2.w = pkh(bh_[6], bh_[7]); w3.x = pkh(bh_[8], bh_[9]); w3.y = pkh(bh_[10], bh_[11]); w3.z = pkh(bh_[12], bh_[13]); w3.w = pkh(bh_[14], bh_[15]);
            u32x4* br = (u32x4*)(BK + lane * 32);
            br[0] = (u32x4){w2.x, w2.y, w0.x, w0.y}; br[1] = (u32x4){w2.z, w2.w, w0.z, w0.w}; br[2] = (u32x4){w3.x, w3.y, w1.x, w1.y}; br[3] = (u32x4){w3.z, w3.w, w1.z, w1.w};
            ((float*)(blk + CB_Q16))[lane] = q16;
        }
        const int fr = lane & 15, fq = lane >> 4;
        f32x4 lab = zero4(), lak = zero4(), lrb = zero4(), lrk = zero4();
#pragma unroll
        for (int ks = 0; ks < 2; ++ks) {
            const h16x8 fa = *(const LAS h16x8*)(AR + fr * CP_PITCH + (ks * 32 + fq * 8) * 2), fR = *(const LAS h16x8*)(AR + (16 + fr) * CP_PITCH + (ks * 32 + fq * 8) * 2);
            const h16x8 fb = *(const LAS h16x8*)(BKt + fr * CP_PITCH + (ks * 32 + fq * 8) * 2), fk = *(const LAS h16x8*)(BKt + (16 + fr) * CP_PITCH + (ks * 32 + fq * 8) * 2);
            lab = __builtin_amdgcn_mfma_f32_16x16x32_f16(fb, fa, lab, 0, 0, 0); lak = __builtin_amdgcn_mfma_f32_16x16x32_f16(fk, fa, lak, 0, 0, 0);
            lrb = __builtin_amdgcn_mfma_f32_16x16x32_f16(fb, fR, lrb, 0, 0, 0); lrk = __builtin_amdgcn_mfma_f32_16x16x32_f16(fk, fR, lrk, 0, 0, 0);
        }
#pragma unroll
        for (int j = 0; j < 4; ++j) { const int tc = 4 * fq + j; if (tc >= fr) { lab[j] = 0.f; lak[j] = 0.f; } if (tc > fr) { lrb[j] = 0.f; lrk[j] = 0.f; } }
        *(LAS f32x4*)(LAB + fr * 16 + 4 * fq) = lab;
        *(u32x2*)(ATL + fr * 80 + 64 + 4 * fq) = pk4(lak); { const u32x2 pb = pk4(lrb), pk = pk4(lrk); *(u32x4*)(RLL + fr * 96 + 64 + 8 * fq) = (u32x4){pb.x, pb.y, pk.x, pk.y}; }
        {
            const int cc = lane & 15; float tr[16];
#pragma unroll
            for (int t = 0; t < 16; ++t) { float acc = (t == cc) ? 1.0f : 0.0f;
#pragma unroll
                for (int j = 0; j < 16; ++j) if (j < t) acc += LAB[t * 16 + j] * tr[j];
                tr[t] = acc; }
            if (lane < 16) {
#pragma unroll
                for (int t = 0; t < 16; ++t) TT[t * 16 + cc] = (h16)tr[t]; }
        }
    }
#undef CP_LOADS
}
constexpr int CS_NS = 12, CS_D = 10, CS_SLOT = 11264, CS_VR = CS_NS * CS_SLOT;
DI void rwkv_cscan(LAS unsigned char* lds, const unsigned char* CBG, const h16* Vg, float* YS, int bid, int G, int wave, int lane) {
    for (int task = bid; task < 256; task += G) {
        const int bh = (task & 7) * 8 + (task >> 5), vs = (task >> 3) & 3, b = bh >> 5, hd = bh & 31, fr = lane & 15, fq = lane >> 4;
        const unsigned char* src = CBG + (size_t)bh * 512 * CB_BYTES;
        __syncthreads();
        const h16* vsrc = Vg + (size_t)(b * SEQ + ((lane & 31) >> 1)) * D + hd * 64 + vs * 16 + (lane & 1) * 8;
#define CS_ISSUE(n_) do { const unsigned char* g_ = src + (size_t)(n_) * CB_BYTES + lane * 16; LAS unsigned char* l_ = lds + ((n_) % CS_NS) * CS_SLOT; \
            for (int i = wave - 4; i < 11; i += 4) __builtin_amdgcn_global_load_lds((const unsigned*)(g_ + i * 1024), (LAS unsigned*)(l_ + i * 1024), 16, 0, 0); \
            if (wave == 7) __builtin_amdgcn_global_load_lds((const unsigned*)(vsrc + (size_t)(n_) * 16 * D), (LAS unsigned*)(lds + CS_VR + ((n_) % CS_NS) * 1024), 16, 0, 0); } while (0)
        if (wave >= 4) { for (int i = 0; i < CS_D; ++i) CS_ISSUE(i); asm volatile("s_waitcnt vmcnt(24)" ::: "memory"); static_assert(CS_D == 10, "vmcnt(24) = 3 x (CS_D - 2)"); }
#define CS_BAR do { asm volatile("s_waitcnt lgkmcnt(0)" ::: "memory"); __builtin_amdgcn_s_barrier(); asm volatile("" ::: "memory"); } while (0)
        CS_BAR;
        if (wave >= 4) {
            for (int n = 0; n < 512; ++n) {
                CS_ISSUE(n + CS_D < 512 ? n + CS_D : 511);
                asm volatile("s_waitcnt vmcnt(24)" ::: "memory");
                CS_BAR;
            }
        } else if (wave == 0) {
            struct Ops { f32x4 qq[4]; h16 vr[4]; h16x8 at[2], rl[2], rbk, bk[4]; h16x4 atv, ttx; };
#define CS_H8(lo_, hi_) __builtin_bit_cast(h16x8, (u32x4){(lo_).x, (lo_).y, (hi_).x, (hi_).y})
#define CS_SCHED __builtin_amdgcn_sched_barrier(0)
#define CS_STEP(S, T, n_) do { const int nn_ = (n_) + 1 < 512 ? (n_) + 1 : 511; const LAS unsigned char* blk = lds + (nn_ % CS_NS) * CS_SLOT; const LAS unsigned char* vimg = lds + CS_VR + (nn_ % CS_NS) * 1024; \
                const h16x4 vt4_ = (h16x4){S.vr[0], S.vr[1], S.vr[2], S.vr[3]}; const u32x2 vt2_ = __builtin_bit_cast(u32x2, vt4_); \
                const h16x8 xa0 = CS_H8(pk4(X[0]), pk4(X[1])), xa1 = CS_H8(pk4(X[2]), pk4(X[3]));                                                     \
                f32x4 wg = zero4();                                                                                                                    \
                wg = __builtin_amdgcn_mfma_f32_16x16x32_f16(S.at[0], xa0, wg, 0, 0, 0); \
                wg = __builtin_amdgcn_mfma_f32_16x16x32_f16(S.at[1], xa1, wg, 0, 0, 0); \
                wg = __builtin_amdgcn_mfma_f32_16x16x16f16(S.atv, vt4_, wg, 0, 0, 0); \
                f32x4 yt = zero4();                                                                                                                    \
                yt = __builtin_amdgcn_mfma_f32_16x16x32_f16(S.rl[0], xa0, yt, 0, 0, 0); \
                yt = __builtin_amdgcn_mfma_f32_16x16x32_f16(S.rl[1], xa1, yt, 0, 0, 0); \
                f32x4 qx[4]; _Pragma("unroll") for (int ct = 0; ct < 4; ++ct) qx[ct] = X[ct] * S.qq[ct]; \
                CS_SCHED; \
                _Pragma("unroll") for (int j = 0; j < 4; ++j) T.vr[j] = *(const LAS h16*)(vimg + (4 * fq + j) * 32 + fr * 2);                          \
                _Pragma("unroll") for (int ct = 0; ct < 4; ++ct) T.qq[ct] = *(const LAS f32x4*)(blk + CB_Q16 + (16 * ct + 4 * fq) * 4); \
                CS_SCHED; \
                f32x4 ut = zero4();                                                                                                                    \
                ut = __builtin_amdgcn_mfma_f32_16x16x16f16(S.ttx, __builtin_bit_cast(h16x4, pk4(wg)), ut, 0, 0, 0); \
                CS_SCHED; \
                _Pragma("unroll") for (int ct = 0; ct < 4; ++ct) T.bk[ct] = *(const LAS h16x8*)(blk + CB_BK + (16 * ct + fr) * 64 + fq * 16); \
                _Pragma("unroll") for (int sx = 0; sx < 2; ++sx) T.at[sx] = *(const LAS h16x8*)(blk + CB_ATL + fr * 160 + (sx * 4 + fq) * 16); \
                CS_SCHED; \
                const h16x8 uva = CS_H8(pk4(ut), vt2_); \
                  \
                _Pragma("unroll") for (int ct = 0; ct < 4; ++ct) X[ct] = __builtin_amdgcn_mfma_f32_16x16x32_f16(S.bk[ct], uva, qx[ct], 0, 0, 0); \
                yt = __builtin_amdgcn_mfma_f32_16x16x32_f16(S.rbk, uva, yt, 0, 0, 0); \
                CS_SCHED; \
                _Pragma("unroll") for (int sx = 0; sx < 2; ++sx) T.rl[sx] = *(const LAS h16x8*)(blk + CB_RLL + fr * 192 + (sx * 4 + fq) * 16); \
                T.atv = *(const LAS h16x4*)(blk + CB_ATL + fr * 160 + 128 + fq * 8); T.ttx = *(const LAS h16x4*)(blk + CB_TT + fr * 32 + fq * 8); \
                T.rbk = *(const LAS h16x8*)(blk + CB_RLL + fr * 192 + 128 + fq * 16); \
                float* yp = YS + ((size_t)bh * SEQ + (n_) * 16 + 4 * fq) * 64 + vs * 16 + fr; \
                _Pragma("unroll") for (int j = 0; j < 4; ++j) yp[j * 64] = yt[j]; } while (0)
            f32x4 X[4]; X[0] = zero4(); X[1] = zero4(); X[2] = zero4(); X[3] = zero4();
            Ops A, B;
            {   const LAS unsigned char* blk = lds; const LAS unsigned char* vimg = lds + CS_VR;
#pragma unroll
                for (int j = 0; j < 4; ++j) A.vr[j] = *(const LAS h16*)(vimg + (4 * fq + j) * 32 + fr * 2);
#pragma unroll
                for (int ct = 0; ct < 4; ++ct) { A.qq[ct] = *(const LAS f32x4*)(blk + CB_Q16 + (16 * ct + 4 * fq) * 4); A.bk[ct] = *(const LAS h16x8*)(blk + CB_BK + (16 * ct + fr) * 64 + fq * 16); }
#pragma unroll
                for (int sx = 0; sx < 2; ++sx) { A.at[sx] = *(const LAS h16x8*)(blk + CB_ATL + fr * 160 + (sx * 4 + fq) * 16); A.rl[sx] = *(const LAS h16x8*)(blk + CB_RLL + fr * 192 + (sx * 4 + fq) * 16); }
                A.atv = *(const LAS h16x4*)(blk + CB_ATL + fr * 160 + 128 + fq * 8); A.ttx = *(const LAS h16x4*)(blk + CB_TT + fr * 32 + fq * 8); A.rbk = *(const LAS h16x8*)(blk + CB_RLL + fr * 192 + 128 + fq * 16); }
            for (int n = 0; n < 512; n += 2) {
                CS_STEP(A, B, n); CS_BAR;
                CS_STEP(B, A, n + 1); CS_BAR;
            }
#undef CS_STEP
#undef CS_SCHED
#undef CS_H8
        } else {
            for (int n = 0; n < 512; ++n) CS_BAR;
        }
#undef CS_BAR
#undef CS_ISSUE
    }
}
DI void rwkv_post(const float* YS, const h16* Vg, const float* BON, const h16* Gt, const float* gg, const float* gb, h16* O, int gw, int NGW, int lane) {
    for (int task = gw; task < M * 8; task += NGW) { const int m = task >> 3, hg = task & 7, hd = hg * 4 + (lane >> 4), e0 = (lane & 15) * 4, col = hd * 64 + e0, b = m >> 13, t = m & (SEQ - 1);
        const size_t rb = (size_t)(b * 32 + hd) * SEQ + t;
        const f32x4 y = *(const f32x4*)(YS + rb * 64 + e0);
        const h16x4 v4 = *(const h16x4*)(Vg + (size_t)m * D + col), g4 = *(const h16x4*)(Gt + (size_t)m * D + col); const float bonus = BON[(size_t)m * 32 + hd];
        const f32x4 gn4 = *(const f32x4*)(gg + col), gb4 = *(const f32x4*)(gb + col);
        const float mean = dpp_allreduce16((y[0] + y[1]) + (y[2] + y[3])) * (1.0f / 64.0f); const f32x4 d = y - mean;
        const float var = dpp_allreduce16((d[0] * d[0] + d[1] * d[1]) + (d[2] * d[2] + d[3] * d[3])) * (1.0f / 64.0f);
        const f32x4 o = (d * (1.0f / sqrtf(var + 64e-5f)) * gn4 + gb4 + __builtin_convertvector(v4, f32x4) * bonus) * __builtin_convertvector(g4, f32x4);
        *(u32x2*)(O + (size_t)m * D + col) = pk4(o); }
}

struct Args { const float* in[33]; float* out; unsigned char* ws; int ph_lo, ph_hi, variant; };
constexpr int PH_PER_LAYER = 16, N_PHASES = 1 + 4 * PH_PER_LAYER;

#define CAS __attribute__((address_space(4)))
DI const CAS char* kargs() { const CAS char* kp = (const CAS char*)__builtin_amdgcn_kernarg_segment_ptr(); asm volatile("" : "+s"(kp)); return kp; }
DI const float* inp(int i) { return ((const float* const CAS*)kargs())[i]; }
DI unsigned char* wsp(size_t off) { return *(unsigned char* const CAS*)(kargs() + 272) + off; }
DI float* outp() { return *(float* const CAS*)(kargs() + 264); }
static_assert(offsetof(Args, out) == 264 && offsetof(Args, ws) == 272 && offsetof(Args, ph_lo) == 280, "Args layout");

__global__ void __launch_bounds__(NTHR, 2) mega(Args args) {
    extern __shared__ __attribute__((aligned(16))) unsigned char lds_raw[];
    LAS unsigned char* lds = (LAS unsigned char*)lds_raw;
    const int G = gridDim.x, bid = blockIdx.x;
    const int wave0 = __builtin_amdgcn_readfirstlane(threadIdx.x >> 6);
    {
        volatile LAS unsigned* MISC0 = (volatile LAS unsigned*)(lds + MISC_OFF);
        for (int u = threadIdx.x; u < (LDS_BYTES - MISC_OFF) / 4; u += NTHR) MISC0[u] = 0u;
        __syncthreads();
    }
    XcdBarrier bar = xcd_barrier_post((unsigned*)(args.ws + WS_CTL) + 4096, (volatile LAS unsigned*)(lds + MISC_OFF) + 8);
    const int lo = args.ph_lo, hi = args.ph_hi;
#define IN(k) (lo <= (k) && (k) < hi)
#define SEAM(k) do { if (IN(k) && IN((k) + 1)) xcd_barrier(bar, wave0); } while (0)
#define TCOORDS int wave = wave0; asm volatile("" : "+s"(wave)); int lane = lane_id(); int tid = wave * 64 + lane; \
    const int gw = bid * NWAVES + wave, NGW = G * NWAVES, gtid = bid * NTHR + tid, NT = G * NTHR; (void)lane; (void)gw; (void)NGW; (void)gtid; (void)NT;

    if (IN(0)) {
        TCOORDS
        cvt_flat(inp(0), (h16*)wsp(WS_XH0), (size_t)M * D, gtid, NT);
        float* cosT = (float*)wsp(WS_COS); float* sinT = (float*)wsp(WS_SIN);
        for (int i = gtid; i < SEQ * 128; i += NT) { const int pos = i >> 7, f = i & 127;
            const float pf = (float)pow(10000.0, (double)f / 128.0); const float inv = 1.0f / pf; const float ang = (float)pos * inv;
            const float c = (float)cos((double)ang), sn = (float)sin((double)ang);
            cosT[i] = c; sinT[i] = sn; }
    }
    SEAM(0);

    for (int L = 0; L < 4; ++L) {
        const int kind = L % 3, P0 = 1 + L * PH_PER_LAYER;
        const size_t xhc_off = (L & 1) ? WS_XH1 : WS_XH0, xho_off = (L & 1) ? WS_XH0 : WS_XH1;
        const size_t mixo_off = (kind == 0) ? WS_XF : WS_OV + (kind == 1 ? OV_SWAO : OV_RKV);
        const int kout = (kind == 0) ? 4096 : 2048;

        if (IN(P0 + 0) && !(SKIPMASK & 1)) {
            TCOORDS
            LAS float* scr = (LAS float*)(lds + wave * 16384);
            unsigned char* WMIX = wsp(WS_WMIX); unsigned char* WCOM = wsp(WS_WCOM);
            if (kind == 0) {
                const float* w = inp(4) + (size_t)(L / 3) * D * 12288;
                cvt_job(w, 12288, D, 2048, 0, (h16*)(WMIX + W_RETA), D, 0, scr, gw, NGW, lane);
                cvt_job(w, 12288, D, 2048, 2048, (h16*)(WMIX + W_RETA), D, 2048, scr, gw, NGW, lane);
                cvt_job(w, 12288, D, 4096, 8192, (h16*)(WMIX + W_RETA), D, 4096, scr, gw, NGW, lane);
                cvt_job(w, 12288, D, 4096, 4096, (h16*)(WMIX + W_RETB), D, 0, scr, gw, NGW, lane);
                cvt_job(inp(6) + (size_t)(L / 3) * 4096 * D, D, 4096, D, 0, (h16*)(WMIX + W_OUT), 4096, 0, scr, gw, NGW, lane);
            } else if (kind == 1) {
                cvt_job(inp(7), 2560, D, 2560, 0, (h16*)(WMIX + W_SWAQKV), D, 0, scr, gw, NGW, lane);
                cvt_job(inp(9), D, D, D, 0, (h16*)(WMIX + W_OUT), D, 0, scr, gw, NGW, lane);
            } else {
                h16* w1 = (h16*)(WMIX + W_RW1); h16* w2 = (h16*)(WMIX + W_RW2);
                for (int j = 0; j < 3; ++j) cvt_job(inp(12) + (size_t)j * D * D, D, D, D, 0, w1, D, j * D, scr, gw, NGW, lane);
                cvt_job(inp(14), 96, D, 96, 0, w1, D, 6144, scr, gw, NGW, lane); zero_rows(w1, D, 6144 + 96, 160, gtid, NT);
                cvt_job(inp(17), 96, D, 96, 0, w1, D, 6400, scr, gw, NGW, lane); zero_rows(w1, D, 6400 + 96, 160, gtid, NT);
                cvt_job(inp(19), 256, D, 256, 0, w1, D, 6656, scr, gw, NGW, lane);
                cvt_small(inp(15), D, 96, D, w2, 256, 0, gtid, NT);
                cvt_small(inp(18), D, 96, D, w2, 256, 2048, gtid, NT);
                cvt_job(inp(20), D, 256, D, 0, w2, 256, 4096, scr, gw, NGW, lane);
                cvt_job(inp(26), D, D, D, 0, (h16*)(WMIX + W_OUT), D, 0, scr, gw, NGW, lane);
            }
            cvt_job<true>(inp(27) + (size_t)L * D * DFF2, DFF2, D, DFF2, 0, (h16*)(WCOM + W_UP), D, 0, scr, gw, NGW, lane);
            cvt_job(inp(30) + (size_t)L * DFF * D, D, DFF, D, 0, (h16*)(WCOM + W_DOWN), DFF, 0, scr, gw, NGW, lane);
            cvt_job(inp(31) + (size_t)L * 256 * D, D, 256, D, 0, (h16*)(WCOM + W_PP), 256, 0, scr, gw, NGW, lane);
            cvt_job(inp(32) + (size_t)L * D * D, D, D, D, 0, (h16*)(WCOM + W_GATE), D, 0, scr, gw, NGW, lane);
            cvt_flat(inp(1) + (size_t)L * M * 256, (h16*)wsp(WS_PH), (size_t)M * 256, gtid, NT);
        }
        SEAM(P0 + 0);

        if (kind == 0) {
            if (IN(P0 + 1) && !(SKIPMASK & 2)) {
                { unsigned char* OV = wsp(WS_OV);
                  Gemm g{(const h16*)wsp(xhc_off), (const h16*)wsp(WS_WMIX + W_RETA), M, 8192, D, D, D}; StaticOrder S; S.init(M, 8192, G, bid);
                  EpiRetA E{(h16*)(OV + OV_Q), (h16*)(OV + OV_K), (h16*)(OV + OV_SG), (const float*)wsp(WS_COS), (const float*)wsp(WS_SIN), (h16*)(OV + OV_KT)};
                  gemm_phase<EpiRetA>(lds, g, S, E, wave0); }
                { unsigned char* OV = wsp(WS_OV);
                  Gemm g{(const h16*)wsp(WS_WMIX + W_RETB), (const h16*)wsp(xhc_off), 4096, M, D, D, D}; StaticOrder S; S.init(4096, M, G, bid);
                  EpiRetB E{(h16*)(OV + OV_VT)};
                  gemm_phase<EpiRetB>(lds, g, S, E, wave0); }
            }
            SEAM(P0 + 1);
            if (IN(P0 + 2) && !(SKIPMASK & 4)) { TCOORDS unsigned char* OV = wsp(WS_OV);
                ret_scan(lds, (const h16*)(OV + OV_KT), (const h16*)(OV + OV_VT), (h16*)(OV + OV_RALL), bid, G, wave, lane); }
            SEAM(P0 + 2);
            if (IN(P0 + 3) && !(SKIPMASK & 8)) { TCOORDS unsigned char* OV = wsp(WS_OV);
                ret_core(lds, (const h16*)(OV + OV_Q), (const h16*)(OV + OV_K), (const h16*)(OV + OV_VT), (const h16*)(OV + OV_RALL), (const h16*)(OV + OV_SG), (h16*)wsp(mixo_off), inp(5) + (size_t)(L / 3) * 4096, bid, G, tid, wave, lane); }
            SEAM(P0 + 3);
        } else if (kind == 1) {
            if (IN(P0 + 1)) { Gemm g{(const h16*)wsp(xhc_off), (const h16*)wsp(WS_WMIX + W_SWAQKV), M, 2560, D, D, D}; StaticOrder S; S.init(M, 2560, G, bid);
                EpiH16 E{(h16*)wsp(WS_OV + OV_QKV), 2560, 2048, 0.125f}; gemm_phase<EpiH16>(lds, g, S, E, wave0); }
            SEAM(P0 + 1);
            if (IN(P0 + 2) && !(SKIPMASK & 16)) { TCOORDS swa_attn(lds, (const h16*)wsp(WS_OV + OV_QKV), inp(8), inp(10), (h16*)wsp(mixo_off), bid, G, tid, wave, lane); }
            SEAM(P0 + 2);
        } else {
            if (IN(P0 + 1) && !(SKIPMASK & 128)) { TCOORDS rwkv_prep((const h16*)wsp(xhc_off), inp(11), (h16*)wsp(WS_OV + OV_LX), gtid, NT); }
            SEAM(P0 + 1);
            if (IN(P0 + 2)) { Gemm g{(const h16*)wsp(WS_OV + OV_LX), (const h16*)wsp(WS_WMIX + W_RW1), M, 6912, D, D, D}; StaticOrder S; S.init(M, 6912, G, bid);
                EpiRw1 E{(h16*)wsp(WS_OV + OV_RKV), (h16*)wsp(WS_OV + OV_MID)}; gemm_phase<EpiRw1>(lds, g, S, E, wave0); }
            SEAM(P0 + 2);
            if (IN(P0 + 3)) { Gemm g{(const h16*)wsp(WS_OV + OV_MID), (const h16*)wsp(WS_WMIX + W_RW2), M, 6144, 256, 256, 256}; StaticOrder S; S.init(M, 6144, G, bid);
                EpiRw2 E{(h16*)wsp(WS_OV + OV_WAG), inp(13), inp(16)}; gemm_phase<EpiRw2>(lds, g, S, E, wave0); }
            SEAM(P0 + 3);
            if (IN(P0 + 4)) { TCOORDS rwkv_cprep(lds, (const h16*)wsp(WS_OV + OV_RKV), (const h16*)wsp(WS_OV + OV_WAG), inp(21), inp(22), inp(23), wsp(WS_OV + OV_LX), (float*)wsp(WS_OV + OV_MID), gw, NGW, wave, lane); }
            SEAM(P0 + 4);
            if (IN(P0 + 5) && !(SKIPMASK & 32)) { TCOORDS rwkv_cscan(lds, wsp(WS_OV + OV_LX), (const h16*)wsp(WS_OV + OV_RKV) + (size_t)2 * M * D, (float*)wsp(WS_OV + OV_WAG), bid, G, wave, lane); }
            SEAM(P0 + 5);
            if (IN(P0 + 6)) { TCOORDS rwkv_post((const float*)wsp(WS_OV + OV_WAG), (const h16*)wsp(WS_OV + OV_RKV) + (size_t)2 * M * D, (const float*)wsp(WS_OV + OV_MID), (const h16*)wsp(WS_OV + OV_WAG) + (size_t)2 * M * D, inp(24), inp(25), (h16*)wsp(mixo_off), gw, NGW, lane); }
            SEAM(P0 + 6);
        }

        if (IN(P0 + 8)) { Gemm g{(const h16*)wsp(mixo_off), (const h16*)wsp(WS_WMIX + W_OUT), M, D, kout, kout, kout}; StaticOrder S; S.init(M, D, G, bid);
            EpiRes E{(const h16*)wsp(xhc_off), (h16*)wsp(WS_YF)}; gemm_phase<EpiRes>(lds, g, S, E, wave0); }
        SEAM(P0 + 8);
        if (IN(P0 + 9)) { TCOORDS ln_rows((const h16*)wsp(WS_YF), inp(2) + (size_t)(L * 2 + 0) * D, inp(3) + (size_t)(L * 2 + 0) * D, (h16*)wsp(xho_off), gw, NGW, lane); }
        SEAM(P0 + 9);
        if (IN(P0 + 10)) { Gemm g{(const h16*)wsp(xho_off), (const h16*)wsp(WS_WCOM + W_UP), M, DFF2, D, D, D}; StaticOrder S; S.init(M, DFF2, G, bid);
#if ONE_LAUNCH
            { EpiUp E{(h16*)wsp(WS_OV + OV_ACT), (float*)wsp(WS_OV + OV_HALO), inp(28) + (size_t)L * 3 * DFF2, inp(29) + (size_t)L * DFF2, (LAS float*)(lds + 131072)}; gemm_phase<EpiUp>(lds, g, S, E, wave0); } }
#else
            if (*(const int CAS*)(kargs() + 288)) { EpiUpT<true> E{(h16*)wsp(WS_OV + OV_ACT), (float*)wsp(WS_OV + OV_HALO), inp(28) + (size_t)L * 3 * DFF2, inp(29) + (size_t)L * DFF2, (LAS float*)(lds + 131072)}; gemm_phase<EpiUpT<true>>(lds, g, S, E, wave0); }
            else { EpiUp E{(h16*)wsp(WS_OV + OV_ACT), (float*)wsp(WS_OV + OV_HALO), inp(28) + (size_t)L * 3 * DFF2, inp(29) + (size_t)L * DFF2, (LAS float*)(lds + 131072)}; gemm_phase<EpiUp>(lds, g, S, E, wave0); } }
#endif
        SEAM(P0 + 10);
        if (IN(P0 + 11)) {
            { TCOORDS ffn_fixup((const float*)wsp(WS_OV + OV_HALO), inp(28) + (size_t)L * 3 * DFF2, inp(29) + (size_t)L * DFF2, (h16*)wsp(WS_OV + OV_ACT), gtid, NT); }
            Gemm g{(const h16*)wsp(WS_PH), (const h16*)wsp(WS_WCOM + W_PP), M, D, 256, 256, 256}; StaticOrder S; S.init(M, D, G, bid);
            EpiH16 E{(h16*)wsp(WS_OV + OV_PP), D, 0, 1.0f}; gemm_phase<EpiH16>(lds, g, S, E, wave0);
        }
        SEAM(P0 + 11);
        if (IN(P0 + 12)) { Gemm g{(const h16*)wsp(WS_OV + OV_ACT), (const h16*)wsp(WS_WCOM + W_DOWN), M, D, DFF, DFF, DFF}; StaticOrder S; S.init(M, D, G, bid);
            EpiRes E{(const h16*)wsp(xho_off), (h16*)wsp(WS_YF)}; gemm_phase<EpiRes>(lds, g, S, E, wave0); }
        SEAM(P0 + 12);
        if (IN(P0 + 13)) { TCOORDS ln_rows((const h16*)wsp(WS_YF), inp(2) + (size_t)(L * 2 + 1) * D, inp(3) + (size_t)(L * 2 + 1) * D, (h16*)wsp(xhc_off), gw, NGW, lane); }
        SEAM(P0 + 13);
        if (IN(P0 + 14)) { Gemm g{(const h16*)wsp(xhc_off), (const h16*)wsp(WS_WCOM + W_GATE), M, D, D, D, D}; StaticOrder S; S.init(M, D, G, bid);
            EpiPle E{(const h16*)wsp(xhc_off), (const h16*)wsp(WS_OV + OV_PP), outp(), (L == 3) ? (h16*)nullptr : (h16*)wsp(xho_off)}; gemm_phase<EpiPle>(lds, g, S, E, wave0); }
        if (L < 3) SEAM(P0 + 14);
    }
#undef IN
#undef SEAM
#undef TCOORDS
}

static bool phase_exists(int ph) {
    if (ph == 0) return true;
    const int L = (ph - 1) / PH_PER_LAYER, p = (ph - 1) % PH_PER_LAYER, kind = L % 3;
    if (p == 0 || (p >= 8 && p <= 14)) return true;
    if (kind == 0) return p >= 1 && p <= 3;
    if (kind == 1) return p >= 1 && p <= 2;
    return p >= 1 && p <= 6;
}
extern "C" void kernel_launch(void* const* d_in, const int* in_sizes, int n_in, void* d_out, int out_size, void* d_ws, size_t ws_size, hipStream_t stream) {
    static int grid = 0;
    if (grid == 0) {
        if (n_in != 33 || in_sizes[0] != M * D || out_size != M * D || ws_size < WS_END) { fprintf(stderr, "kernel_launch: unexpected shapes (n_in %d, in0 %d, out %d, ws %zu < %zu)\n", n_in, n_in > 0 ? in_sizes[0] : -1, out_size, ws_size, (size_t)WS_END); grid = -1; return; }
        int dev = 0, cus = 0, per_cu = 0;
        if (hipGetDevice(&dev) != hipSuccess || hipDeviceGetAttribute(&cus, hipDeviceAttributeMultiprocessorCount, dev) != hipSuccess) { grid = -1; return; }
        if (hipFuncSetAttribute((const void*)mega, hipFuncAttributeMaxDynamicSharedMemorySize, LDS_BYTES) != hipSuccess) { fprintf(stderr, "kernel_launch: hipFuncSetAttribute failed\n"); grid = -1; return; }
        if (hipOccupancyMaxActiveBlocksPerMultiprocessor(&per_cu, (const void*)mega, NTHR, LDS_BYTES) != hipSuccess || per_cu < 1) fprintf(stderr, "kernel_launch: occupancy query says %d\n", per_cu);
        (void)hipGetLastError();
        grid = cus;
    }
    if (grid < 0) return;
    (void)hipMemsetAsync((char*)d_ws + WS_CTL, 0, CTL_ZERO_BYTES, stream);
    Args a{};
    for (int i = 0; i < 33; ++i) a.in[i] = (const float*)d_in[i];
    a.out = (float*)d_out; a.ws = (unsigned char*)d_ws;
#if ONE_LAUNCH
    a.ph_lo = 0; a.ph_hi = N_PHASES;
    hipLaunchKernelGGL(mega, dim3(grid), dim3(NTHR), LDS_BYTES, stream, a);
#else
    for (int ph = 0; ph < N_PHASES; ++ph) { if (!phase_exists(ph)) continue; a.ph_lo = ph; a.ph_hi = ph + 1;
        if (ph == PROBE_PH) { a.variant = PROBE_VAR; for (int r = 0; r < PROBE_N; ++r) hipLaunchKernelGGL(mega, dim3(grid), dim3(NTHR), LDS_BYTES, stream, a); }
        a.variant = 0;
        hipLaunchKernelGGL(mega, dim3(grid), dim3(NTHR), LDS_BYTES, stream, a); }
#endif
}
```

Measured before the change: 9.629 ms.

## Switch GEMMs to bf16 MFMA and fold LayerNorm into GEMM epilogues

All MFMA calls in the shared GEMM pipeline now use bf16 inputs, and weight, activation and input conversions are rewritten to produce bf16. LayerNorm now only writes per-row statistics plus a bf16 normalized copy; the residual and PLE epilogues re-apply the normalization on the fly from those stats instead of reading a materialized fp16 LN output. The PLE projection GEMM moves into the up-projection phase with a custom tile order that fills idle workgroups, and a couple of grid barriers are dropped. This removes extra passes over activations and some seams, but lowers precision and adds epilogue arithmetic.

Result: faster. 9.330 ms (-3.1%).

```diff
diff --git a/kernel.hip b/kernel.hip
--- a/kernel.hip
+++ b/kernel.hip
@@ -38,12 +38,15 @@
 constexpr size_t MiB = 1u << 20;
 constexpr size_t WS_CTL = 0, CTL_ZERO_BYTES = 1 * MiB;
 constexpr size_t WS_COS = 1 * MiB, WS_SIN = 5 * MiB;
+constexpr size_t WS_STAT = 9 * MiB;
 constexpr size_t WS_PH = 17 * MiB;
 constexpr size_t WS_WMIX = 25 * MiB;
 constexpr size_t WS_WCOM = 97 * MiB;
 constexpr size_t WS_XF = 171 * MiB;
 constexpr size_t WS_YF = 299 * MiB;
 constexpr size_t WS_XH0 = 427 * MiB, WS_XH1 = 491 * MiB;
+constexpr size_t WS_XBQ = WS_YF + 64 * MiB;
+constexpr size_t WS_XBP = 555 * MiB + 704 * MiB;
 constexpr size_t WS_OV = 555 * MiB;
 constexpr size_t WS_END = 1376 * MiB;
 constexpr size_t W_RETA = 0, W_RETB = 32 * MiB, W_OUT = 56 * MiB;
@@ -60,6 +63,11 @@
 constexpr int MISC_OFF = 151552;
 
 DI unsigned pkh(float a, float b) { f32x2 v = {a, b}; h16x2 h = __builtin_convertvector(v, h16x2); return __builtin_bit_cast(unsigned, h); }
+typedef __bf16 bf16x2_t __attribute__((ext_vector_type(2)));
+typedef __bf16 bf16x8_t __attribute__((ext_vector_type(8)));
+DI unsigned pkb(float a, float b) { f32x2 v = {a, b}; bf16x2_t h = __builtin_convertvector(v, bf16x2_t); return __builtin_bit_cast(unsigned, h); }
+DI u32x2 pkb4(f32x4 v) { u32x2 r; r.x = pkb(v[0], v[1]); r.y = pkb(v[2], v[3]); return r; }
+DI u32x4 pkb8(f32x4 a, f32x4 b) { u32x4 r; r.x = pkb(a[0], a[1]); r.y = pkb(a[2], a[3]); r.z = pkb(b[0], b[1]); r.w = pkb(b[2], b[3]); return r; }
 DI u32x2 pk4(f32x4 v) { u32x2 r; r.x = pkh(v[0], v[1]); r.y = pkh(v[2], v[3]); return r; }
 DI u32x4 pk8(f32x4 a, f32x4 b) { u32x4 r; r.x = pkh(a[0], a[1]); r.y = pkh(a[2], a[3]); r.z = pkh(b[0], b[1]); r.w = pkh(b[2], b[3]); return r; }
 DI int lane_id() { unsigned m = ~0u; asm volatile("" : "+s"(m)); int l = (int)__builtin_amdgcn_mbcnt_hi(m, __builtin_amdgcn_mbcnt_lo(m, 0u)); asm volatile("" : "+v"(l)); return l; }
@@ -97,8 +105,18 @@
         u.pm = fm + ((wgid % nig) % gsz); u.pn = (wgid % nig) / gsz; return true;
     }
 };
-template <class Epi, bool ALIGN_EPI = true>
-__device__ __forceinline__ void gemm_phase(LAS unsigned char* lds, const Gemm g, const StaticOrder& S, const Epi& E, int wave0) {
+struct PPOrder {
+    int G, c, r;
+    __host__ __device__ void init(int nup, int G_, int c_) { G = G_; c = c_; r = nup % G_; }
+    __host__ __device__ bool next(int i, Unit& u) const {
+        int t;
+        if (G == 256 && r == 192) { if (c >= 192) { if (i >= 5) return false; t = 192 + (c - 192) * 5 + i; } else { if (i >= 1) return false; t = c; } }
+        else { t = i * G + c; if (t >= 512) return false; }
+        u.pm = t >> 3; u.pn = t & 7; return true;
+    }
+};
+template <class Epi, bool ALIGN_EPI = true, class Order = StaticOrder>
+__device__ __forceinline__ void gemm_phase(LAS unsigned char* lds, const Gemm g, const Order& S, const Epi& E, int wave0) {
     int wid = wave0; asm volatile("" : "+s"(wid));
     const int lane = lane_id();
     const int tid = wid * 64 + lane, wr = wid >> 2, wc = wid & 3, fr = lane & 15, fq = lane >> 4;
@@ -120,7 +138,7 @@
 #define PG8_LDA(dst, b, h) do { _Pragma("unroll") for (int m = 0; m < 4; ++m) _Pragma("unroll") for (int k = 0; k < 2; ++k) dst[m][k] = *(const LAS h16x8*)(lds + PG8_SA(b, h) + aoff + m * 2048 + k * 1024); } while (0)
 #define PG8_LDB(dst, b, h) do { _Pragma("unroll") for (int n = 0; n < 2; ++n) _Pragma("unroll") for (int k = 0; k < 2; ++k) dst[n][k] = *(const LAS h16x8*)(lds + PG8_SB(b, h) + boff + n * 2048 + k * 1024); } while (0)
 #define PG8_MMA(ai, bj, At, Bt) do { __builtin_amdgcn_s_setprio(1); _Pragma("unroll") for (int m = 0; m < 4; ++m) _Pragma("unroll") for (int n = 0; n < 2; ++n) _Pragma("unroll") for (int k = 0; k < 2; ++k) \
-        acc[ai][bj][m][n] = __builtin_amdgcn_mfma_f32_16x16x32_f16(Bt[n][k], At[m][k], acc[ai][bj][m][n], 0, 0, 0); __builtin_amdgcn_s_setprio(0); } while (0)
+        acc[ai][bj][m][n] = __builtin_amdgcn_mfma_f32_16x16x32_bf16(__builtin_bit_cast(bf16x8_t, Bt[n][k]), __builtin_bit_cast(bf16x8_t, At[m][k]), acc[ai][bj][m][n], 0, 0, 0); __builtin_amdgcn_s_setprio(0); } while (0)
 #define PG8_WAIT_V(n) asm volatile("s_waitcnt vmcnt(" #n ")" ::: "memory")
 #define PG8_WAIT_L(n) asm volatile("s_waitcnt lgkmcnt(" #n ")" ::: "memory")
 #define PG8_BAR __builtin_amdgcn_s_barrier()
@@ -190,34 +208,59 @@
 #undef PG8_SCHED
 }
 }
-using pg8::Unit; using pg8::Gemm; using pg8::StaticOrder; using pg8::gemm_phase;
+using pg8::Unit; using pg8::Gemm; using pg8::StaticOrder; using pg8::PPOrder; using pg8::gemm_phase;
 typedef const f32x4 (&AccRef)[2][2][4][2];
 
-struct EpiRes {
+template <bool LNRES> struct EpiResT {
     static constexpr bool PERM = true; static constexpr bool ROWPERM = false;
-    const h16* res; h16* out;
+    const h16* res; h16* out; const float* stat; const float* gain; const float* bias;
     DI size_t a_off(const Unit&) const { return 0; }
     DI void pre(LAS unsigned char*, const Unit&, int, int) const {}
     DI void operator()(AccRef acc, const Unit& u, int ui, int wr, int wc, int fr, int fq) const {
         const int row0 = u.pm * 256 + wr * 64 + fr, col0 = u.pn * 256 + wc * 32 + 8 * fq;
-        h16x8 r8[2][4][2];
-#pragma unroll
-        for (int ai = 0; ai < 2; ++ai)
+        if constexpr (!LNRES) {
+            h16x8 q8[2][4][2];
+#pragma unroll
+            for (int ai = 0; ai < 2; ++ai)
+#pragma unroll
+                for (int m = 0; m < 4; ++m)
+#pragma unroll
+                    for (int bj = 0; bj < 2; ++bj) q8[ai][m][bj] = *(const h16x8*)(res + (size_t)(row0 + ai * 128 + m * 16) * D + col0 + bj * 128);
+#pragma unroll
+            for (int ai = 0; ai < 2; ++ai)
+#pragma unroll
+                for (int m = 0; m < 4; ++m)
+#pragma unroll
+                    for (int bj = 0; bj < 2; ++bj) { f32x4 a, b;
+#pragma unroll
+                        for (int j = 0; j < 4; ++j) { a[j] = (float)q8[ai][m][bj][j] * ALPHA + acc[ai][bj][m][0][j]; b[j] = (float)q8[ai][m][bj][4 + j] * ALPHA + acc[ai][bj][m][1][j]; }
+                        *(u32x4*)(out + (size_t)(row0 + ai * 128 + m * 16) * D + col0 + bj * 128) = pk8(a, b); }
+            return;
+        }
+        f32x4 ga[2][2], ba[2][2];
+        if constexpr (LNRES) {
+#pragma unroll
+            for (int bj = 0; bj < 2; ++bj) { ga[bj][0] = *(const f32x4*)(gain + col0 + bj * 128); ga[bj][1] = *(const f32x4*)(gain + col0 + bj * 128 + 4); ba[bj][0] = *(const f32x4*)(bias + col0 + bj * 128); ba[bj][1] = *(const f32x4*)(bias + col0 + bj * 128 + 4); } }
+#pragma unroll
+        for (int ai = 0; ai < 2; ++ai) {
+            h16x8 r8[4][2]; f32x2 st[4];
+#pragma unroll
+            for (int m = 0; m < 4; ++m) { if constexpr (LNRES) st[m] = *(const f32x2*)(stat + 2 * (row0 + ai * 128 + m * 16));
+#pragma unroll
+                for (int bj = 0; bj < 2; ++bj) r8[m][bj] = *(const h16x8*)(res + (size_t)(row0 + ai * 128 + m * 16) * D + col0 + bj * 128); }
 #pragma unroll
             for (int m = 0; m < 4; ++m)
 #pragma unroll
-                for (int bj = 0; bj < 2; ++bj) r8[ai][m][bj] = *(const h16x8*)(res + (size_t)(row0 + ai * 128 + m * 16) * D + col0 + bj * 128);
-#pragma unroll
-        for (int ai = 0; ai < 2; ++ai)
-#pragma unroll
-            for (int m = 0; m < 4; ++m)
-#pragma unroll
                 for (int bj = 0; bj < 2; ++bj) { f32x4 a, b;
 #pragma unroll
-                    for (int j = 0; j < 4; ++j) { a[j] = (float)r8[ai][m][bj][j] * ALPHA + acc[ai][bj][m][0][j]; b[j] = (float)r8[ai][m][bj][4 + j] * ALPHA + acc[ai][bj][m][1][j]; }
+                    for (int j = 0; j < 4; ++j) { float ra = (float)r8[m][bj][j], rb = (float)r8[m][bj][4 + j];
+                        if constexpr (LNRES) { ra = (ra - st[m][0]) * st[m][1] * ga[bj][0][j] + ba[bj][0][j]; rb = (rb - st[m][0]) * st[m][1] * ga[bj][1][j] + ba[bj][1][j]; }
+                        a[j] = ra * ALPHA + acc[ai][bj][m][0][j]; b[j] = rb * ALPHA + acc[ai][bj][m][1][j]; }
                     *(u32x4*)(out + (size_t)(row0 + ai * 128 + m * 16) * D + col0 + bj * 128) = pk8(a, b); }
+        }
     }
 };
+using EpiRes = EpiResT<false>;
 struct EpiH16 {
     static constexpr bool PERM = true; static constexpr bool ROWPERM = false;
     h16* O; int ldc; int scale_cols; float scale;
@@ -317,7 +360,7 @@
                     for (int bj = 0; bj < 2; ++bj) { f32x4 a = acc[ai][bj][m][0], b = acc[ai][bj][m][1];
 #pragma unroll
                         for (int j = 0; j < 4; ++j) { if (t == 0) { a[j] = 1.0f - 2.0f * __builtin_amdgcn_rcpf(1.0f + __expf(2.0f * a[j])); b[j] = 1.0f - 2.0f * __builtin_amdgcn_rcpf(1.0f + __expf(2.0f * b[j])); }     else if (t == 2) { a[j] = sigmoidf_(a[j]); b[j] = sigmoidf_(b[j]); } }
-                        *(u32x4*)(dst + (size_t)(row0 + ai * 128 + m * 16) * 256 + bj * 128) = pk8(a, b); }
+                        *(u32x4*)(dst + (size_t)(row0 + ai * 128 + m * 16) * 256 + bj * 128) = pkb8(a, b); }
         }
     }
 };
@@ -349,26 +392,34 @@
 };
 struct EpiPle {
     static constexpr bool PERM = true; static constexpr bool ROWPERM = false;
-    const h16* x2; const h16* pp; float* outf; h16* xh;
+    const h16* x2; const h16* pp; float* outf; h16* xh; h16* xb; const float* stat; const float* gain; const float* bias; LAS unsigned char* lds_;
     DI size_t a_off(const Unit&) const { return 0; }
-    DI void pre(LAS unsigned char*, const Unit&, int, int) const {}
+    DI void pre(LAS unsigned char* lds, const Unit& u, int ui, int wid) const {
+        if (wid < 2) { const int lane = lane_id(); const float* src = (wid == 0 ? gain : bias) + u.pn * 256 + lane * 4;
+            __builtin_amdgcn_global_load_lds((const unsigned*)src, (LAS unsigned*)(lds + 139264 + (ui & 1) * 4096 + wid * 1024), 16, 0, 0); }
+    }
     DI void operator()(AccRef acc, const Unit& u, int ui, int wr, int wc, int fr, int fq) const {
         const int row0 = u.pm * 256 + wr * 64 + fr, col0 = u.pn * 256 + wc * 32 + 8 * fq;
-#pragma unroll
-        for (int ai = 0; ai < 2; ++ai) {
-            h16x8 x8[4][2], p8[4][2];
-#pragma unroll
-            for (int m = 0; m < 4; ++m)
-#pragma unroll
-                for (int bj = 0; bj < 2; ++bj) { const size_t o = (size_t)(row0 + ai * 128 + m * 16) * D + col0 + bj * 128; x8[m][bj] = *(const h16x8*)(x2 + o); p8[m][bj] = *(const h16x8*)(pp + o); }
-#pragma unroll
-            for (int m = 0; m < 4; ++m)
-#pragma unroll
-                for (int bj = 0; bj < 2; ++bj) { const size_t o = (size_t)(row0 + ai * 128 + m * 16) * D + col0 + bj * 128; f32x4 a, b;
-#pragma unroll
-                    for (int j = 0; j < 4; ++j) { a[j] = (float)x8[m][bj][j] + (float)p8[m][bj][j] * sigmoidf_(acc[ai][bj][m][0][j]); b[j] = (float)x8[m][bj][4 + j] + (float)p8[m][bj][4 + j] * sigmoidf_(acc[ai][bj][m][1][j]); }
-                    if (xh) *(u32x4*)(xh + o) = pk8(a, b); else { *(f32x4*)(outf + o) = a; *(f32x4*)(outf + o + 4) = b; } }
-        }
+        const LAS float* gl = (const LAS float*)(lds_ + 139264 + (ui & 1) * 4096) + wc * 32 + 8 * fq;
+#pragma unroll
+        for (int ai = 0; ai < 2; ++ai)
+#pragma unroll
+            for (int mh = 0; mh < 2; ++mh) {
+                h16x8 x8[2][2], p8[2][2]; f32x2 st[2];
+#pragma unroll
+                for (int mm = 0; mm < 2; ++mm) { const int m = 2 * mh + mm; st[mm] = *(const f32x2*)(stat + 2 * (row0 + ai * 128 + m * 16));
+#pragma unroll
+                    for (int bj = 0; bj < 2; ++bj) { const size_t o = (size_t)(row0 + ai * 128 + m * 16) * D + col0 + bj * 128; x8[mm][bj] = *(const h16x8*)(x2 + o); p8[mm][bj] = *(const h16x8*)(pp + o); } }
+#pragma unroll
+                for (int mm = 0; mm < 2; ++mm)
+#pragma unroll
+                    for (int bj = 0; bj < 2; ++bj) { const int m = 2 * mh + mm; const size_t o = (size_t)(row0 + ai * 128 + m * 16) * D + col0 + bj * 128; f32x4 a, b;
+                        const f32x4 g0 = *(const LAS f32x4*)(gl + bj * 128), g1 = *(const LAS f32x4*)(gl + bj * 128 + 4), b0 = *(const LAS f32x4*)(gl + 256 + bj * 128), b1 = *(const LAS f32x4*)(gl + 256 + bj * 128 + 4);
+#pragma unroll
+                        for (int j = 0; j < 4; ++j) { const float xa = ((float)x8[mm][bj][j] - st[mm][0]) * st[mm][1] * g0[j] + b0[j], xc = ((float)x8[mm][bj][4 + j] - st[mm][0]) * st[mm][1] * g1[j] + b1[j];
+                            a[j] = xa + (float)p8[mm][bj][j] * sigmoidf_(acc[ai][bj][m][0][j]); b[j] = xc + (float)p8[mm][bj][4 + j] * sigmoidf_(acc[ai][bj][m][1][j]); }
+                        if (xh) { *(u32x4*)(xh + o) = pk8(a, b); if (xb) *(u32x4*)(xb + o) = pkb8(a, b); } else { *(f32x4*)(outf + o) = a; *(f32x4*)(outf + o + 4) = b; } }
+            }
     }
 };
 DI float row_shr1f(float old, float x) { return __builtin_bit_cast(float, __builtin_amdgcn_update_dpp(__builtin_bit_cast(int, old), __builtin_bit_cast(int, x), 0x111, 0xF, 0xF, false)); }
@@ -392,7 +443,7 @@
 #pragma unroll
                 for (int ai = 0; ai < 2; ++ai)
 #pragma unroll
-                    for (int m = 0; m < 4; ++m) *(u32x2*)(ACT + (size_t)(u.pm * 256 + ai * 128 + wr * 64 + m * 16 + fr) * DFF + cu) = pk4(acc[ai][0][m][n] * acc[ai][1][m][n]); }
+                    for (int m = 0; m < 4; ++m) *(u32x2*)(ACT + (size_t)(u.pm * 256 + ai * 128 + wr * 64 + m * 16 + fr) * DFF + cu) = pkb4(acc[ai][0][m][n] * acc[ai][1][m][n]); }
             return;
         }
         if (fr == 15) {
@@ -444,7 +495,7 @@
                     for (int m = 0; m < 4; ++m) { f32x4 o;
 #pragma unroll
                         for (int j = 0; j < 4; ++j) o[j] = hg[m][j] * sigmoidf_(hg[m][j]) * hu[m][j];
-                        const u32x2 pk_ = pk4(o); if (n == 0) P0[m] = pk_; else *(u32x4*)(arow + (size_t)m * DFF) = (u32x4){P0[m].x, P0[m].y, pk_.x, pk_.y}; } }
+                        const u32x2 pk_ = pkb4(o); if (n == 0) P0[m] = pk_; else *(u32x4*)(arow + (size_t)m * DFF) = (u32x4){P0[m].x, P0[m].y, pk_.x, pk_.y}; } }
             }
         }
     }
@@ -462,7 +513,7 @@
         f32x4 o;
 #pragma unroll
         for (int j = 0; j < 4; ++j) o[j] = hg[j] * sigmoidf_(hg[j]) * hu[j];
-        *(u32x2*)(ACT + (size_t)(pm * 256 + r) * DFF + c) = pk4(o); }
+        *(u32x2*)(ACT + (size_t)(pm * 256 + r) * DFF + c) = pkb4(o); }
 }
 
 #define XB_TMO      128
@@ -540,19 +591,24 @@
         const int c = lane & 7;
 #pragma unroll
         for (int j = 0; j < 4; ++j) { const int n = (lane >> 3) + 8 * j; const LAS float* s = scr + (8 * c) * 33 + n;
-            u32x4 o; o.x = pkh(s[0 * 33], s[1 * 33]); o.y = pkh(s[2 * 33], s[3 * 33]); o.z = pkh(s[4 * 33], s[5 * 33]); o.w = pkh(s[6 * 33], s[7 * 33]);
+            u32x4 o; o.x = pkb(s[0 * 33], s[1 * 33]); o.y = pkb(s[2 * 33], s[3 * 33]); o.z = pkb(s[4 * 33], s[5 * 33]); o.w = pkb(s[6 * 33], s[7 * 33]);
             *(u32x4*)(WT + (size_t)(row0 + n0 + n) * ldt + k0 + 8 * c) = o; }
         asm volatile("s_waitcnt lgkmcnt(0)" ::: "memory");
     }
 }
 DI void cvt_small(const float* W, int ldw, int Ksrc, int nrows, h16* WT, int ldt, int row0, int gtid, int NT) {
-    for (int i = gtid; i < nrows * ldt; i += NT) { const int n = i / ldt, k = i % ldt; WT[(size_t)(row0 + n) * ldt + k] = (h16)(k < Ksrc ? W[(size_t)k * ldw + n] : 0.f); }
+    for (int i = gtid; i < nrows * ldt; i += NT) { const int n = i / ldt, k = i % ldt; const unsigned pb_ = pkb(k < Ksrc ? W[(size_t)k * ldw + n] : 0.f, 0.f); ((unsigned short*)WT)[(size_t)(row0 + n) * ldt + k] = (unsigned short)pb_; }
 }
 DI void zero_rows(h16* WT, int ldt, int row0, int nrows, int gtid, int NT) {
     for (int i = gtid; i < nrows * ldt / 8; i += NT) *(u32x4*)(WT + (size_t)row0 * ldt + (size_t)i * 8) = __builtin_bit_cast(u32x4, zero4());
 }
-DI void cvt_flat(const float* src, h16* dst, size_t n, int gtid, int NT) {
-    for (size_t i = (size_t)gtid * 8; i < n; i += (size_t)NT * 8) { const f32x4 a = *(const f32x4*)(src + i), b = *(const f32x4*)(src + i + 4); *(u32x4*)(dst + i) = pk8(a, b); }
+DI void cvt_flat(const float* src, h16* dsth, h16* dstb, size_t n, int gtid, int NT) {
+    for (size_t i0 = (size_t)gtid * 8; i0 < n; i0 += (size_t)NT * 32) {
+        f32x4 a[4], b[4];
+#pragma unroll
+        for (int u = 0; u < 4; ++u) { const size_t i = i0 + (size_t)u * NT * 8; if (i < n) { a[u] = *(const f32x4*)(src + i); b[u] = *(const f32x4*)(src + i + 4); } }
+#pragma unroll
+        for (int u = 0; u < 4; ++u) { const size_t i = i0 + (size_t)u * NT * 8; if (i < n) { if (dsth) *(u32x4*)(dsth + i) = pk8(a[u], b[u]); if (dstb) *(u32x4*)(dstb + i) = pkb8(a[u], b[u]); } } }
 }
 DI float dpp_rowsum16(float v) {
     v += __builtin_bit_cast(float, __builtin_amdgcn_update_dpp(0, __builtin_bit_cast(int, v), 0xB1, 0xF, 0xF, false));
@@ -563,15 +619,16 @@
 }
 DI float wave_sum_dpp(float v) { v = dpp_rowsum16(v); const int b = __builtin_bit_cast(int, v);
     return (__builtin_bit_cast(float, __builtin_amdgcn_readlane(b, 0)) + __builtin_bit_cast(float, __builtin_amdgcn_readlane(b, 16))) + (__builtin_bit_cast(float, __builtin_amdgcn_readlane(b, 32)) + __builtin_bit_cast(float, __builtin_amdgcn_readlane(b, 48))); }
-DI void ln_rows(const h16* src, const float* gain, const float* bias, h16* dsth, int gw, int NGW, int lane) {
-    for (int m0 = 2 * gw; m0 < M; m0 += 2 * NGW) {
-        h16x8 raw[2][4];
-#pragma unroll
-        for (int r = 0; r < 2; ++r) { const h16x8* xr = (const h16x8*)(src + (size_t)(m0 + r) * D) + lane;
+constexpr int LNR = 8;
+DI void ln_rows(const h16* src, const float* gain, const float* bias, h16* dsth, float* stat, h16* dstb, int gw, int NGW, int lane) {
+    for (int m0 = LNR * gw; m0 < M; m0 += LNR * NGW) {
+        h16x8 raw[LNR][4];
+#pragma unroll
+        for (int r = 0; r < LNR; ++r) { const h16x8* xr = (const h16x8*)(src + (size_t)(m0 + r) * D) + lane;
 #pragma unroll
             for (int j = 0; j < 4; ++j) raw[r][j] = xr[64 * j]; }
 #pragma unroll
-        for (int r = 0; r < 2; ++r) { float v[4][8]; float sm = 0.f;
+        for (int r = 0; r < LNR; ++r) { float v[4][8]; float sm = 0.f;
 #pragma unroll
             for (int j = 0; j < 4; ++j)
 #pragma unroll
@@ -582,11 +639,12 @@
 #pragma unroll
                 for (int e = 0; e < 8; ++e) { v[j][e] -= mean; s2 += v[j][e] * v[j][e]; }
             const float rstd = 1.0f / sqrtf(wave_sum_dpp(s2) * (1.f / D) + LN_EPS);
+            if (stat && lane == 0) *(f32x2*)(stat + 2 * (m0 + r)) = (f32x2){mean, rstd};
 #pragma unroll
             for (int j = 0; j < 4; ++j) { const int c = 8 * lane + 512 * j; const f32x4 g0 = *(const f32x4*)(gain + c), g1 = *(const f32x4*)(gain + c + 4), b0 = *(const f32x4*)(bias + c), b1 = *(const f32x4*)(bias + c + 4); f32x4 o0, o1;
 #pragma unroll
                 for (int e = 0; e < 4; ++e) { o0[e] = v[j][e] * rstd * g0[e] + b0[e]; o1[e] = v[j][4 + e] * rstd * g1[e] + b1[e]; }
-                *(u32x4*)(dsth + (size_t)(m0 + r) * D + c) = pk8(o0, o1); }
+                if (dsth) *(u32x4*)(dsth + (size_t)(m0 + r) * D + c) = pk8(o0, o1); *(u32x4*)(dstb + (size_t)(m0 + r) * D + c) = pkb8(o0, o1); }
         }
     }
 }
@@ -746,7 +804,7 @@
             for (int e = 0; e < 8; ++e) { const int col = (e >> 2) * 256 + wc * 64 + (e & 3) * 16 + fq * 4; f32x4 o;
 #pragma unroll
                 for (int j = 0; j < 4; ++j) o[j] = (acc[m][e][j] - mean[m]) * rstd[m] * gg[e][j] * (float)s4[e][j];
-                *(u32x2*)(OG + ro + col) = pk4(o); } }
+                *(u32x2*)(OG + ro + col) = pkb4(o); } }
     }
 #undef R2_FRESH
 #undef R2_ISSUE
@@ -820,20 +878,27 @@
             for (int dt = 0; dt < 2; ++dt)
 #pragma unroll
                 for (int g4 = 0; g4 < 4; ++g4) { f32x4 ov = {o[dt][4 * g4] * inv, o[dt][4 * g4 + 1] * inv, o[dt][4 * g4 + 2] * inv, o[dt][4 * g4 + 3] * inv};
-                    *(u32x2*)(orow + 32 * dt + 8 * g4 + 4 * h) = pk4(ov); }
+                    *(u32x2*)(orow + 32 * dt + 8 * g4 + 4 * h) = pkb4(ov); }
         }
     }
 }
 
 DI void rwkv_prep(const h16* __restrict__ X, const float* __restrict__ mix, h16* __restrict__ LX, int gtid, int NT) {
-    for (int i = gtid; i < M * (D / 8); i += NT) { const int m = i >> 8, c = (i & 255) * 8; const h16x8 xh = *(const h16x8*)(X + (size_t)m * D + c);
-        h16x8 ph = {0, 0, 0, 0, 0, 0, 0, 0}; if ((m & (SEQ - 1)) != 0) ph = *(const h16x8*)(X + (size_t)(m - 1) * D + c);
-        f32x4 x0, x1, d0, d1;
-#pragma unroll
-        for (int j = 0; j < 4; ++j) { x0[j] = (float)xh[j]; x1[j] = (float)xh[4 + j]; d0[j] = (float)ph[j] - x0[j]; d1[j] = (float)ph[4 + j] - x1[j]; }
-#pragma unroll
-        for (int s = 0; s < 6; ++s) { const int mr = (s == 0) ? 0 : (s == 1) ? 2 : (s == 2) ? 3 : (s == 3) ? 1 : s; const f32x4 m0 = *(const f32x4*)(mix + mr * D + c), m1 = *(const f32x4*)(mix + mr * D + c + 4);
-            *(u32x4*)(LX + (size_t)s * M * D + (size_t)m * D + c) = pk8(x0 + d0 * m0, x1 + d1 * m1); } }
+    constexpr int PU = 4;
+    for (int i0 = gtid; i0 < M * (D / 8); i0 += PU * NT) {
+        h16x8 xh[PU], ph[PU];
+#pragma unroll
+        for (int u = 0; u < PU; ++u) { const int i = i0 + u * NT; if (i < M * (D / 8)) { const int m = i >> 8, c = (i & 255) * 8; xh[u] = *(const h16x8*)(X + (size_t)m * D + c);
+            ph[u] = (h16x8){0, 0, 0, 0, 0, 0, 0, 0}; if ((m & (SEQ - 1)) != 0) ph[u] = *(const h16x8*)(X + (size_t)(m - 1) * D + c); } }
+#pragma unroll
+        for (int u = 0; u < PU; ++u) { const int i = i0 + u * NT; if (i < M * (D / 8)) { const int m = i >> 8, c = (i & 255) * 8;
+            f32x4 x0, x1, d0, d1;
+#pragma unroll
+            for (int j = 0; j < 4; ++j) { x0[j] = (float)xh[u][j]; x1[j] = (float)xh[u][4 + j]; d0[j] = (float)ph[u][j] - x0[j]; d1[j] = (float)ph[u][4 + j] - x1[j]; }
+#pragma unroll
+            for (int s = 0; s < 6; ++s) { const int mr = (s == 0) ? 0 : (s == 1) ? 2 : (s == 2) ? 3 : (s == 3) ? 1 : s; const f32x4 m0 = *(const f32x4*)(mix + mr * D + c), m1 = *(const f32x4*)(mix + mr * D + c + 4);
+                *(u32x4*)(LX + (size_t)s * M * D + (size_t)m * D + c) = pkb8(x0 + d0 * m0, x1 + d1 * m1); } } }
+    }
 }
 constexpr int CB_ATL = 0, CB_RLL = 2560, CB_TT = 5632, CB_BK = 6144, CB_Q16 = 10240, CB_BYTES = 10496;
 DI float dpp_allreduce16(float v) {
@@ -926,13 +991,13 @@
 #define CS_ISSUE(n_) do { const unsigned char* g_ = src + (size_t)(n_) * CB_BYTES + lane * 16; LAS unsigned char* l_ = lds + ((n_) % CS_NS) * CS_SLOT; \
             for (int i = wave - 4; i < 11; i += 4) __builtin_amdgcn_global_load_lds((const unsigned*)(g_ + i * 1024), (LAS unsigned*)(l_ + i * 1024), 16, 0, 0); \
             if (wave == 7) __builtin_amdgcn_global_load_lds((const unsigned*)(vsrc + (size_t)(n_) * 16 * D), (LAS unsigned*)(lds + CS_VR + ((n_) % CS_NS) * 1024), 16, 0, 0); } while (0)
-        if (wave >= 4) { for (int i = 0; i < CS_D; ++i) CS_ISSUE(i); asm volatile("s_waitcnt vmcnt(24)" ::: "memory"); static_assert(CS_D == 10, "vmcnt(24) = 3 x (CS_D - 2)"); }
+        if (wave >= 4) { for (int i = 0; i < CS_D; ++i) CS_ISSUE(i); asm volatile("s_waitcnt vmcnt(21)" ::: "memory"); static_assert(CS_D == 10 && CS_NS == 12, "vmcnt(21) = 3 x (CS_D - 3)"); }
 #define CS_BAR do { asm volatile("s_waitcnt lgkmcnt(0)" ::: "memory"); __builtin_amdgcn_s_barrier(); asm volatile("" ::: "memory"); } while (0)
         CS_BAR;
         if (wave >= 4) {
-            for (int n = 0; n < 512; ++n) {
-                CS_ISSUE(n + CS_D < 512 ? n + CS_D : 511);
-                asm volatile("s_waitcnt vmcnt(24)" ::: "memory");
+            for (int n = 0; n < 512; n += 2) {
+                CS_ISSUE(n + CS_D < 512 ? n + CS_D : 511); CS_ISSUE(n + 1 + CS_D < 512 ? n + 1 + CS_D : 511);
+                asm volatile("s_waitcnt vmcnt(21)" ::: "memory");
                 CS_BAR;
             }
         } else if (wave == 0) {
@@ -951,25 +1016,26 @@
                 yt = __builtin_amdgcn_mfma_f32_16x16x32_f16(S.rl[1], xa1, yt, 0, 0, 0); \
                 f32x4 qx[4]; _Pragma("unroll") for (int ct = 0; ct < 4; ++ct) qx[ct] = X[ct] * S.qq[ct]; \
                 CS_SCHED; \
+                _Pragma("unroll") for (int sx = 0; sx < 2; ++sx) T.at[sx] = *(const LAS h16x8*)(blk + CB_ATL + fr * 160 + (sx * 4 + fq) * 16);            \
                 _Pragma("unroll") for (int j = 0; j < 4; ++j) T.vr[j] = *(const LAS h16*)(vimg + (4 * fq + j) * 32 + fr * 2);                          \
-                _Pragma("unroll") for (int ct = 0; ct < 4; ++ct) T.qq[ct] = *(const LAS f32x4*)(blk + CB_Q16 + (16 * ct + 4 * fq) * 4); \
+                T.atv = *(const LAS h16x4*)(blk + CB_ATL + fr * 160 + 128 + fq * 8); \
                 CS_SCHED; \
                 f32x4 ut = zero4();                                                                                                                    \
                 ut = __builtin_amdgcn_mfma_f32_16x16x16f16(S.ttx, __builtin_bit_cast(h16x4, pk4(wg)), ut, 0, 0, 0); \
                 CS_SCHED; \
-                _Pragma("unroll") for (int ct = 0; ct < 4; ++ct) T.bk[ct] = *(const LAS h16x8*)(blk + CB_BK + (16 * ct + fr) * 64 + fq * 16); \
-                _Pragma("unroll") for (int sx = 0; sx < 2; ++sx) T.at[sx] = *(const LAS h16x8*)(blk + CB_ATL + fr * 160 + (sx * 4 + fq) * 16); \
+                _Pragma("unroll") for (int sx = 0; sx < 2; ++sx) T.rl[sx] = *(const LAS h16x8*)(blk + CB_RLL + fr * 192 + (sx * 4 + fq) * 16); \
+                _Pragma("unroll") for (int ct = 0; ct < 4; ++ct) T.qq[ct] = *(const LAS f32x4*)(blk + CB_Q16 + (16 * ct + 4 * fq) * 4); \
+                T.ttx = *(const LAS h16x4*)(blk + CB_TT + fr * 32 + fq * 8); \
                 CS_SCHED; \
                 const h16x8 uva = CS_H8(pk4(ut), vt2_); \
                   \
                 _Pragma("unroll") for (int ct = 0; ct < 4; ++ct) X[ct] = __builtin_amdgcn_mfma_f32_16x16x32_f16(S.bk[ct], uva, qx[ct], 0, 0, 0); \
                 yt = __builtin_amdgcn_mfma_f32_16x16x32_f16(S.rbk, uva, yt, 0, 0, 0); \
                 CS_SCHED; \
-                _Pragma("unroll") for (int sx = 0; sx < 2; ++sx) T.rl[sx] = *(const LAS h16x8*)(blk + CB_RLL + fr * 192 + (sx * 4 + fq) * 16); \
-                T.atv = *(const LAS h16x4*)(blk + CB_ATL + fr * 160 + 128 + fq * 8); T.ttx = *(const LAS h16x4*)(blk + CB_TT + fr * 32 + fq * 8); \
+                _Pragma("unroll") for (int ct = 0; ct < 4; ++ct) T.bk[ct] = *(const LAS h16x8*)(blk + CB_BK + (16 * ct + fr) * 64 + fq * 16); \
                 T.rbk = *(const LAS h16x8*)(blk + CB_RLL + fr * 192 + 128 + fq * 16); \
-                float* yp = YS + ((size_t)bh * SEQ + (n_) * 16 + 4 * fq) * 64 + vs * 16 + fr; \
-                _Pragma("unroll") for (int j = 0; j < 4; ++j) yp[j * 64] = yt[j]; } while (0)
+                h16* yp = (h16*)YS + ((size_t)bh * SEQ + (n_) * 16 + 4 * fq) * 64 + vs * 16 + fr;     \
+                _Pragma("unroll") for (int j = 0; j < 4; ++j) yp[j * 64] = (h16)yt[j]; } while (0)
             f32x4 X[4]; X[0] = zero4(); X[1] = zero4(); X[2] = zero4(); X[3] = zero4();
             Ops A, B;
             {   const LAS unsigned char* blk = lds; const LAS unsigned char* vimg = lds + CS_VR;
@@ -981,29 +1047,36 @@
                 for (int sx = 0; sx < 2; ++sx) { A.at[sx] = *(const LAS h16x8*)(blk + CB_ATL + fr * 160 + (sx * 4 + fq) * 16); A.rl[sx] = *(const LAS h16x8*)(blk + CB_RLL + fr * 192 + (sx * 4 + fq) * 16); }
                 A.atv = *(const LAS h16x4*)(blk + CB_ATL + fr * 160 + 128 + fq * 8); A.ttx = *(const LAS h16x4*)(blk + CB_TT + fr * 32 + fq * 8); A.rbk = *(const LAS h16x8*)(blk + CB_RLL + fr * 192 + 128 + fq * 16); }
             for (int n = 0; n < 512; n += 2) {
-                CS_STEP(A, B, n); CS_BAR;
-                CS_STEP(B, A, n + 1); CS_BAR;
+                CS_STEP(A, B, n); CS_STEP(B, A, n + 1);
+                __builtin_amdgcn_s_barrier(); asm volatile("" ::: "memory");
             }
 #undef CS_STEP
 #undef CS_SCHED
 #undef CS_H8
         } else {
-            for (int n = 0; n < 512; ++n) CS_BAR;
+            for (int n = 0; n < 512; n += 2) CS_BAR;
         }
 #undef CS_BAR
 #undef CS_ISSUE
     }
 }
 DI void rwkv_post(const float* YS, const h16* Vg, const float* BON, const h16* Gt, const float* gg, const float* gb, h16* O, int gw, int NGW, int lane) {
-    for (int task = gw; task < M * 8; task += NGW) { const int m = task >> 3, hg = task & 7, hd = hg * 4 + (lane >> 4), e0 = (lane & 15) * 4, col = hd * 64 + e0, b = m >> 13, t = m & (SEQ - 1);
-        const size_t rb = (size_t)(b * 32 + hd) * SEQ + t;
-        const f32x4 y = *(const f32x4*)(YS + rb * 64 + e0);
-        const h16x4 v4 = *(const h16x4*)(Vg + (size_t)m * D + col), g4 = *(const h16x4*)(Gt + (size_t)m * D + col); const float bonus = BON[(size_t)m * 32 + hd];
-        const f32x4 gn4 = *(const f32x4*)(gg + col), gb4 = *(const f32x4*)(gb + col);
-        const float mean = dpp_allreduce16((y[0] + y[1]) + (y[2] + y[3])) * (1.0f / 64.0f); const f32x4 d = y - mean;
-        const float var = dpp_allreduce16((d[0] * d[0] + d[1] * d[1]) + (d[2] * d[2] + d[3] * d[3])) * (1.0f / 64.0f);
-        const f32x4 o = (d * (1.0f / sqrtf(var + 64e-5f)) * gn4 + gb4 + __builtin_convertvector(v4, f32x4) * bonus) * __builtin_convertvector(g4, f32x4);
-        *(u32x2*)(O + (size_t)m * D + col) = pk4(o); }
+    constexpr int PU = 4;
+    for (int task0 = gw; task0 < M * 8; task0 += PU * NGW) {
+        f32x4 y[PU]; h16x4 v4[PU], g4[PU]; float bonus[PU]; f32x4 gn4[PU], gb4[PU];
+#pragma unroll
+        for (int u = 0; u < PU; ++u) { const int task = task0 + u * NGW; if (task < M * 8) { const int m = task >> 3, hg = task & 7, hd = hg * 4 + (lane >> 4), e0 = (lane & 15) * 4, col = hd * 64 + e0, b = m >> 13, t = m & (SEQ - 1);
+            const size_t rb = (size_t)(b * 32 + hd) * SEQ + t;
+            y[u] = __builtin_convertvector(*(const h16x4*)((const h16*)YS + rb * 64 + e0), f32x4);
+            v4[u] = *(const h16x4*)(Vg + (size_t)m * D + col); g4[u] = *(const h16x4*)(Gt + (size_t)m * D + col); bonus[u] = BON[(size_t)m * 32 + hd];
+            gn4[u] = *(const f32x4*)(gg + col); gb4[u] = *(const f32x4*)(gb + col); } }
+#pragma unroll
+        for (int u = 0; u < PU; ++u) { const int task = task0 + u * NGW; if (task < M * 8) { const int m = task >> 3, hg = task & 7, hd = hg * 4 + (lane >> 4), e0 = (lane & 15) * 4, col = hd * 64 + e0;
+            const float mean = dpp_allreduce16((y[u][0] + y[u][1]) + (y[u][2] + y[u][3])) * (1.0f / 64.0f); const f32x4 d = y[u] - mean;
+            const float var = dpp_allreduce16((d[0] * d[0] + d[1] * d[1]) + (d[2] * d[2] + d[3] * d[3])) * (1.0f / 64.0f);
+            const f32x4 o = (d * (1.0f / sqrtf(var + 64e-5f)) * gn4[u] + gb4[u] + __builtin_convertvector(v4[u], f32x4) * bonus[u]) * __builtin_convertvector(g4[u], f32x4);
+            *(u32x2*)(O + (size_t)m * D + col) = pkb4(o); } }
+    }
 }
 
 struct Args { const float* in[33]; float* out; unsigned char* ws; int ph_lo, ph_hi, variant; };
@@ -1035,14 +1108,13 @@
 
     if (IN(0)) {
         TCOORDS
-        cvt_flat(inp(0), (h16*)wsp(WS_XH0), (size_t)M * D, gtid, NT);
+        cvt_flat(inp(0), (h16*)wsp(WS_XH0), (h16*)wsp(WS_XBP), (size_t)M * D, gtid, NT);
         float* cosT = (float*)wsp(WS_COS); float* sinT = (float*)wsp(WS_SIN);
         for (int i = gtid; i < SEQ * 128; i += NT) { const int pos = i >> 7, f = i & 127;
             const float pf = (float)pow(10000.0, (double)f / 128.0); const float inv = 1.0f / pf; const float ang = (float)pos * inv;
             const float c = (float)cos((double)ang), sn = (float)sin((double)ang);
             cosT[i] = c; sinT[i] = sn; }
     }
-    SEAM(0);
 
     for (int L = 0; L < 4; ++L) {
         const int kind = L % 3, P0 = 1 + L * PH_PER_LAYER;
@@ -1079,18 +1151,18 @@
             cvt_job(inp(30) + (size_t)L * DFF * D, D, DFF, D, 0, (h16*)(WCOM + W_DOWN), DFF, 0, scr, gw, NGW, lane);
             cvt_job(inp(31) + (size_t)L * 256 * D, D, 256, D, 0, (h16*)(WCOM + W_PP), 256, 0, scr, gw, NGW, lane);
             cvt_job(inp(32) + (size_t)L * D * D, D, D, D, 0, (h16*)(WCOM + W_GATE), D, 0, scr, gw, NGW, lane);
-            cvt_flat(inp(1) + (size_t)L * M * 256, (h16*)wsp(WS_PH), (size_t)M * 256, gtid, NT);
-        }
-        SEAM(P0 + 0);
+            cvt_flat(inp(1) + (size_t)L * M * 256, (h16*)nullptr, (h16*)wsp(WS_PH), (size_t)M * 256, gtid, NT);
+        }
+        if (kind != 2) SEAM(P0 + 0);
 
         if (kind == 0) {
             if (IN(P0 + 1) && !(SKIPMASK & 2)) {
                 { unsigned char* OV = wsp(WS_OV);
-                  Gemm g{(const h16*)wsp(xhc_off), (const h16*)wsp(WS_WMIX + W_RETA), M, 8192, D, D, D}; StaticOrder S; S.init(M, 8192, G, bid);
+                  Gemm g{(const h16*)wsp(WS_XBP), (const h16*)wsp(WS_WMIX + W_RETA), M, 8192, D, D, D}; StaticOrder S; S.init(M, 8192, G, bid);
                   EpiRetA E{(h16*)(OV + OV_Q), (h16*)(OV + OV_K), (h16*)(OV + OV_SG), (const float*)wsp(WS_COS), (const float*)wsp(WS_SIN), (h16*)(OV + OV_KT)};
                   gemm_phase<EpiRetA>(lds, g, S, E, wave0); }
                 { unsigned char* OV = wsp(WS_OV);
-                  Gemm g{(const h16*)wsp(WS_WMIX + W_RETB), (const h16*)wsp(xhc_off), 4096, M, D, D, D}; StaticOrder S; S.init(4096, M, G, bid);
+                  Gemm g{(const h16*)wsp(WS_WMIX + W_RETB), (const h16*)wsp(WS_XBP), 4096, M, D, D, D}; StaticOrder S; S.init(4096, M, G, bid);
                   EpiRetB E{(h16*)(OV + OV_VT)};
                   gemm_phase<EpiRetB>(lds, g, S, E, wave0); }
             }
@@ -1102,7 +1174,7 @@
                 ret_core(lds, (const h16*)(OV + OV_Q), (const h16*)(OV + OV_K), (const h16*)(OV + OV_VT), (const h16*)(OV + OV_RALL), (const h16*)(OV + OV_SG), (h16*)wsp(mixo_off), inp(5) + (size_t)(L / 3) * 4096, bid, G, tid, wave, lane); }
             SEAM(P0 + 3);
         } else if (kind == 1) {
-            if (IN(P0 + 1)) { Gemm g{(const h16*)wsp(xhc_off), (const h16*)wsp(WS_WMIX + W_SWAQKV), M, 2560, D, D, D}; StaticOrder S; S.init(M, 2560, G, bid);
+            if (IN(P0 + 1)) { Gemm g{(const h16*)wsp(WS_XBP), (const h16*)wsp(WS_WMIX + W_SWAQKV), M, 2560, D, D, D}; StaticOrder S; S.init(M, 2560, G, bid);
                 EpiH16 E{(h16*)wsp(WS_OV + OV_QKV), 2560, 2048, 0.125f}; gemm_phase<EpiH16>(lds, g, S, E, wave0); }
             SEAM(P0 + 1);
             if (IN(P0 + 2) && !(SKIPMASK & 16)) { TCOORDS swa_attn(lds, (const h16*)wsp(WS_OV + OV_QKV), inp(8), inp(10), (h16*)wsp(mixo_off), bid, G, tid, wave, lane); }
@@ -1125,31 +1197,31 @@
         }
 
         if (IN(P0 + 8)) { Gemm g{(const h16*)wsp(mixo_off), (const h16*)wsp(WS_WMIX + W_OUT), M, D, kout, kout, kout}; StaticOrder S; S.init(M, D, G, bid);
-            EpiRes E{(const h16*)wsp(xhc_off), (h16*)wsp(WS_YF)}; gemm_phase<EpiRes>(lds, g, S, E, wave0); }
+            EpiRes E{(const h16*)wsp(xhc_off), (h16*)wsp(WS_YF), nullptr, nullptr, nullptr}; gemm_phase<EpiRes>(lds, g, S, E, wave0); }
         SEAM(P0 + 8);
-        if (IN(P0 + 9)) { TCOORDS ln_rows((const h16*)wsp(WS_YF), inp(2) + (size_t)(L * 2 + 0) * D, inp(3) + (size_t)(L * 2 + 0) * D, (h16*)wsp(xho_off), gw, NGW, lane); }
+        if (IN(P0 + 9)) { TCOORDS ln_rows((const h16*)wsp(WS_YF), inp(2) + (size_t)(L * 2 + 0) * D, inp(3) + (size_t)(L * 2 + 0) * D, (h16*)nullptr, (float*)wsp(WS_STAT), (h16*)wsp(WS_XBQ), gw, NGW, lane); }
         SEAM(P0 + 9);
-        if (IN(P0 + 10)) { Gemm g{(const h16*)wsp(xho_off), (const h16*)wsp(WS_WCOM + W_UP), M, DFF2, D, D, D}; StaticOrder S; S.init(M, DFF2, G, bid);
+        if (IN(P0 + 10)) { Gemm g{(const h16*)wsp(WS_XBQ), (const h16*)wsp(WS_WCOM + W_UP), M, DFF2, D, D, D}; StaticOrder S; S.init(M, DFF2, G, bid);
 #if ONE_LAUNCH
             { EpiUp E{(h16*)wsp(WS_OV + OV_ACT), (float*)wsp(WS_OV + OV_HALO), inp(28) + (size_t)L * 3 * DFF2, inp(29) + (size_t)L * DFF2, (LAS float*)(lds + 131072)}; gemm_phase<EpiUp>(lds, g, S, E, wave0); } }
 #else
             if (*(const int CAS*)(kargs() + 288)) { EpiUpT<true> E{(h16*)wsp(WS_OV + OV_ACT), (float*)wsp(WS_OV + OV_HALO), inp(28) + (size_t)L * 3 * DFF2, inp(29) + (size_t)L * DFF2, (LAS float*)(lds + 131072)}; gemm_phase<EpiUpT<true>>(lds, g, S, E, wave0); }
             else { EpiUp E{(h16*)wsp(WS_OV + OV_ACT), (float*)wsp(WS_OV + OV_HALO), inp(28) + (size_t)L * 3 * DFF2, inp(29) + (size_t)L * DFF2, (LAS float*)(lds + 131072)}; gemm_phase<EpiUp>(lds, g, S, E, wave0); } }
 #endif
+        if (IN(P0 + 10)) { Gemm g{(const h16*)wsp(WS_PH), (const h16*)wsp(WS_WCOM + W_PP), M, D, 256, 256, 256}; PPOrder S; S.init((M / 256) * (DFF2 / 256), G, bid);
+            EpiH16 E{(h16*)wsp(WS_OV + OV_PP), D, 0, 1.0f}; gemm_phase<EpiH16, true, PPOrder>(lds, g, S, E, wave0); }
         SEAM(P0 + 10);
         if (IN(P0 + 11)) {
             { TCOORDS ffn_fixup((const float*)wsp(WS_OV + OV_HALO), inp(28) + (size_t)L * 3 * DFF2, inp(29) + (size_t)L * DFF2, (h16*)wsp(WS_OV + OV_ACT), gtid, NT); }
-            Gemm g{(const h16*)wsp(WS_PH), (const h16*)wsp(WS_WCOM + W_PP), M, D, 256, 256, 256}; StaticOrder S; S.init(M, D, G, bid);
-            EpiH16 E{(h16*)wsp(WS_OV + OV_PP), D, 0, 1.0f}; gemm_phase<EpiH16>(lds, g, S, E, wave0);
         }
         SEAM(P0 + 11);
         if (IN(P0 + 12)) { Gemm g{(const h16*)wsp(WS_OV + OV_ACT), (const h16*)wsp(WS_WCOM + W_DOWN), M, D, DFF, DFF, DFF}; StaticOrder S; S.init(M, D, G, bid);
-            EpiRes E{(const h16*)wsp(xho_off), (h16*)wsp(WS_YF)}; gemm_phase<EpiRes>(lds, g, S, E, wave0); }
+            EpiResT<true> E{(const h16*)wsp(WS_YF), (h16*)wsp(WS_YF), (const float*)wsp(WS_STAT), inp(2) + (size_t)(L * 2 + 0) * D, inp(3) + (size_t)(L * 2 + 0) * D}; gemm_phase<EpiResT<true>>(lds, g, S, E, wave0); }
         SEAM(P0 + 12);
-        if (IN(P0 + 13)) { TCOORDS ln_rows((const h16*)wsp(WS_YF), inp(2) + (size_t)(L * 2 + 1) * D, inp(3) + (size_t)(L * 2 + 1) * D, (h16*)wsp(xhc_off), gw, NGW, lane); }
+        if (IN(P0 + 13)) { TCOORDS ln_rows((const h16*)wsp(WS_YF), inp(2) + (size_t)(L * 2 + 1) * D, inp(3) + (size_t)(L * 2 + 1) * D, (h16*)nullptr, (float*)wsp(WS_STAT) + 2 * M, (h16*)wsp(WS_XBQ), gw, NGW, lane); }
         SEAM(P0 + 13);
-        if (IN(P0 + 14)) { Gemm g{(const h16*)wsp(xhc_off), (const h16*)wsp(WS_WCOM + W_GATE), M, D, D, D, D}; StaticOrder S; S.init(M, D, G, bid);
-            EpiPle E{(const h16*)wsp(xhc_off), (const h16*)wsp(WS_OV + OV_PP), outp(), (L == 3) ? (h16*)nullptr : (h16*)wsp(xho_off)}; gemm_phase<EpiPle>(lds, g, S, E, wave0); }
+        if (IN(P0 + 14)) { Gemm g{(const h16*)wsp(WS_XBQ), (const h16*)wsp(WS_WCOM + W_GATE), M, D, D, D, D}; StaticOrder S; S.init(M, D, G, bid);
+            EpiPle E{(const h16*)wsp(WS_YF), (const h16*)wsp(WS_OV + OV_PP), outp(), (L == 3) ? (h16*)nullptr : (h16*)wsp(xho_off), ((L + 1) % 3 == 2) ? (h16*)nullptr : (h16*)wsp(WS_XBP), (const float*)wsp(WS_STAT) + 2 * M, inp(2) + (size_t)(L * 2 + 1) * D, inp(3) + (size_t)(L * 2 + 1) * D, lds}; gemm_phase<EpiPle>(lds, g, S, E, wave0); }
         if (L < 3) SEAM(P0 + 14);
     }
 #undef IN
```
